# Optimization experiments

Hardware: AMD Instinct MI355X
Metric: run time of the kernel (lower is better)

## Reference

```python
"""Hybrid diffusion / flow-matching backbone block over latent tokens with a context prefix.

DEPTH consecutive layers of one bidirectional hybrid trunk:
  even layers: one combined input projection whose columns feed two parallel head groups,
               [A] S5 complex-diagonal state-space mixer (bidirectional scans, D skip, GLU) and
               [B] multi-head latent attention (low-rank q / kv, decoupled 2-D rotary key);
               the group outputs are concatenated into one output projection.
  odd layers:  one combined input projection feeding
               [C] bidirectional multi-scale retention (chunkwise recurrent, swish gate) and
               [D] grouped-query attention with per-head q/k RMSNorm and 2-D axial rotary;
               outputs concatenated into one output projection.
  every layer: ConvFFN gated MLP (centred width-3 depthwise conv before the activation).
Every sub-layer: pre-RMSNorm + adaLN (shift, scale, gate from SiLU(c) via a per-layer linear),
residual add. Context tokens go through the same weights, are modulated by SiLU(c_ctx) and
read only context tokens; latent tokens read all context and all latent tokens.

Inputs:  x (BATCH, SEQ, D_MODEL), c (BATCH, D_MODEL), ctx (BATCH, CTX_LEN, D_MODEL),
         c_ctx (D_MODEL,), plus per-layer parameters (see setup_inputs).
Output:  latent stream (BATCH, SEQ, D_MODEL) after the final RMSNorm.
"""
import math
import jax
import jax.numpy as jnp
from jax import lax

D_MODEL = 1024
BATCH = 16
SEQ = 2048
DEPTH = 2

GRID_W = 64
CTX_LEN = 256
EPS = 1e-6
ROPE_THETA = 10000.0
Q_BLOCK = 128

S5_WIDTH = D_MODEL // 2
S5_GROUP = 16
S5_GROUPS = S5_WIDTH // S5_GROUP
S5_STATE = 64
MLA_HEADS = 4
MLA_NOPE = 128
MLA_ROPE = 64
MLA_V = 128
MLA_Q_RANK = 3 * D_MODEL // 8
MLA_KV_RANK = D_MODEL // 4
RET_HEADS = 4
RET_DK = 128
RET_DV = 128
RET_CHUNK = 128
GQA_HEADS = 4
GQA_KV_HEADS = 2
GQA_HEAD_DIM = 128
FFN_HIDDEN = ((8 * D_MODEL // 3 + 127) // 128) * 128
CONV_W = 3

AB_SIZES = (S5_WIDTH, MLA_Q_RANK, MLA_KV_RANK, MLA_ROPE)
AB_IN = S5_WIDTH + MLA_Q_RANK + MLA_KV_RANK + MLA_ROPE
AB_OUT = S5_WIDTH + MLA_HEADS * MLA_V
CD_SIZES = (RET_HEADS * RET_DK, RET_HEADS * RET_DK, RET_HEADS * RET_DV, RET_HEADS * RET_DV,
            GQA_HEADS * GQA_HEAD_DIM, GQA_KV_HEADS * GQA_HEAD_DIM, GQA_KV_HEADS * GQA_HEAD_DIM)
CD_IN = 2 * RET_HEADS * RET_DK + 2 * RET_HEADS * RET_DV + (GQA_HEADS + 2 * GQA_KV_HEADS) * GQA_HEAD_DIM
CD_OUT = RET_HEADS * RET_DV + GQA_HEADS * GQA_HEAD_DIM


def rmsnorm(x):
    x32 = x.astype(jnp.float32)
    y = x32 * lax.rsqrt(jnp.mean(x32 * x32, axis=-1, keepdims=True) + EPS)
    return y.astype(x.dtype)


def modulate(h, shift, scale):
    return h * (1.0 + scale) + shift


def heads(t, n_heads):
    return t.reshape(t.shape[:2] + (n_heads, -1))


def split_cols(z, sizes):
    cuts, acc = [], 0
    for s in sizes[:-1]:
        acc += s
        cuts.append(acc)
    return jnp.split(z, cuts, axis=-1)


def rope_tables(rows, cols, dim):
    quarter = dim // 4
    inv = ROPE_THETA ** (-jnp.arange(quarter, dtype=jnp.float32) / quarter)
    ang_r = rows.astype(jnp.float32)[:, None] * inv
    ang_c = cols.astype(jnp.float32)[:, None] * inv
    ang = jnp.concatenate([ang_r, ang_r, ang_c, ang_c], axis=-1)
    return jnp.cos(ang), jnp.sin(ang)


def apply_rope(x, cos, sin):
    r1, r2, c1, c2 = jnp.split(x, 4, axis=-1)
    rot = jnp.concatenate([-r2, r1, -c2, c1], axis=-1)
    return (x * cos[:, None, :] + rot * sin[:, None, :]).astype(x.dtype)


def attend(q, k, v):
    s = jnp.einsum('bqgrd,bkgd->bgrqk', q, k).astype(jnp.float32) * (q.shape[-1] ** -0.5)
    p = jax.nn.softmax(s, axis=-1).astype(v.dtype)
    o = jnp.einsum('bgrqk,bkge->bqgre', p, v)
    return o.reshape(o.shape[:2] + (-1,))


def attend_blocked(q, k, v):
    b, n = q.shape[:2]
    qb = jnp.swapaxes(q.reshape((b, n // Q_BLOCK, Q_BLOCK) + q.shape[2:]), 0, 1)
    o = lax.map(lambda qi: attend(qi, k, v), qb)
    return jnp.swapaxes(o, 0, 1).reshape(b, n, -1)


def zoh_power(ar, ai, k):
    mag = jnp.exp(ar * k)
    return mag * jnp.cos(ai * k), mag * jnp.sin(ai * k)


def s5_discretise(lam_re, lam_im, log_step, b_re, b_im):
    lam_re, lam_im = lam_re.astype(jnp.float32), lam_im.astype(jnp.float32)
    dt = jnp.exp(log_step.astype(jnp.float32))[:, None]
    ar, ai = lam_re * dt, lam_im * dt
    lb_re, lb_im = zoh_power(ar, ai, 1.0)
    den = lam_re * lam_re + lam_im * lam_im
    cf_re = ((lb_re - 1.0) * lam_re + lb_im * lam_im) / den
    cf_im = (lb_im * lam_re - (lb_re - 1.0) * lam_im) / den
    b_re, b_im = b_re.astype(jnp.float32), b_im.astype(jnp.float32)
    bb_re = cf_re[..., None] * b_re - cf_im[..., None] * b_im
    bb_im = cf_re[..., None] * b_im + cf_im[..., None] * b_re
    return ar, ai, bb_re, bb_im


def complex_affine_combine(e1, e2):
    a1r, a1i, b1r, b1i = e1
    a2r, a2i, b2r, b2i = e2
    return (a2r * a1r - a2i * a1i, a2r * a1i + a2i * a1r,
            a2r * b1r - a2i * b1i + b2r, a2r * b1i + a2i * b1r + b2i)


def s5_scan(u, disc, s0):
    ar, ai, bb_re, bb_im = disc
    n = u.shape[1]
    bu_re = jnp.einsum('gph,bngh->bngp', bb_re, u)
    bu_im = jnp.einsum('gph,bngh->bngp', bb_im, u)
    lb_re, lb_im = zoh_power(ar, ai, 1.0)
    a_re = jnp.broadcast_to(lb_re, (1, n) + lb_re.shape)
    a_im = jnp.broadcast_to(lb_im, (1, n) + lb_im.shape)
    _, _, s_re, s_im = lax.associative_scan(complex_affine_combine, (a_re, a_im, bu_re, bu_im), axis=1)
    if s0 is not None:
        k = jnp.arange(1, n + 1, dtype=jnp.float32)[:, None, None]
        p_re, p_im = zoh_power(ar, ai, k)
        s0_re, s0_im = s0[0][:, None], s0[1][:, None]
        s_re, s_im = (s_re + p_re * s0_re - p_im * s0_im,
                      s_im + p_re * s0_im + p_im * s0_re)
    return s_re, s_im


def s5_readout(c_re, c_im, s_re, s_im):
    return (jnp.einsum('ghp,bngp->bngh', c_re.astype(jnp.float32), s_re)
            - jnp.einsum('ghp,bngp->bngh', c_im.astype(jnp.float32), s_im))


def s5_mixer(uc, ux, lam_re, lam_im, log_step, b_re, b_im, c_re, c_im, d_skip, w_glu, b_glu, ctx_out):
    dtype = ux.dtype
    uc32 = uc.astype(jnp.float32).reshape(uc.shape[:2] + (S5_GROUPS, S5_GROUP))
    ux32 = ux.astype(jnp.float32).reshape(ux.shape[:2] + (S5_GROUPS, S5_GROUP))
    d32 = d_skip.astype(jnp.float32)
    yx = d32 * ux32
    yc = d32 * uc32 if ctx_out else None
    for d in range(2):
        flip = (lambda t: jnp.flip(t, axis=1)) if d == 1 else (lambda t: t)
        disc = s5_discretise(lam_re[d], lam_im[d], log_step[d], b_re[d], b_im[d])
        sc_re, sc_im = s5_scan(flip(uc32), disc, None)
        sx_re, sx_im = s5_scan(flip(ux32), disc, (sc_re[:, -1], sc_im[:, -1]))
        yx = yx + flip(s5_readout(c_re[d], c_im[d], sx_re, sx_im))
        if ctx_out:
            yc = yc + flip(s5_readout(c_re[d], c_im[d], sc_re, sc_im))

    def glu(y):
        g = jax.nn.gelu(y.reshape(y.shape[:2] + (S5_WIDTH,)))
        return (g * jax.nn.sigmoid(g @ w_glu.astype(jnp.float32) + b_glu.astype(jnp.float32))).astype(dtype)

    return (glu(yc) if ctx_out else None), glu(yx)


def mla_q(cq, g_q, w_uq, rope):
    q = heads((rmsnorm(cq) * g_q) @ w_uq, MLA_HEADS)
    q_nope, q_rope = q[..., :MLA_NOPE], q[..., MLA_NOPE:]
    if rope is not None:
        q_rope = apply_rope(q_rope, *rope)
    return jnp.concatenate([q_nope, q_rope], axis=-1)[:, :, :, None, :]


def mla_kv(ckv, kr, g_kv, w_ukv, rope):
    kv = heads((rmsnorm(ckv) * g_kv) @ w_ukv, MLA_HEADS)
    k_nope, v = kv[..., :MLA_NOPE], kv[..., MLA_NOPE:]
    kr = kr[:, :, None, :]
    if rope is not None:
        kr = apply_rope(kr, *rope)
    kr = jnp.broadcast_to(kr, k_nope.shape[:3] + (MLA_ROPE,))
    return jnp.concatenate([k_nope, kr], axis=-1), v


def mixer_ab(cn, xn, rope, w_in, w_out, lam_re, lam_im, log_step, b_re, b_im, c_re, c_im, d_skip,
             w_glu, b_glu, g_q, w_uq, g_kv, w_ukv, ctx_out):
    uc, cqc, ckvc, krc = split_cols(cn @ w_in, AB_SIZES)
    ux, cqx, ckvx, krx = split_cols(xn @ w_in, AB_SIZES)
    s5_c, s5_x = s5_mixer(uc, ux, lam_re, lam_im, log_step, b_re, b_im, c_re, c_im, d_skip,
                          w_glu, b_glu, ctx_out)
    kc, vc = mla_kv(ckvc, krc, g_kv, w_ukv, None)
    kx, vx = mla_kv(ckvx, krx, g_kv, w_ukv, rope)
    att_x = attend_blocked(mla_q(cqx, g_q, w_uq, rope),
                           jnp.concatenate([kc, kx], axis=1), jnp.concatenate([vc, vx], axis=1))
    yx = jnp.concatenate([s5_x, att_x], axis=-1) @ w_out
    if not ctx_out:
        return None, yx
    att_c = attend(mla_q(cqc, g_q, w_uq, None), kc, vc)
    return jnp.concatenate([s5_c, att_c], axis=-1) @ w_out, yx


def retention_context_states(k, v, lg):
    L = k.shape[1]
    m = jnp.arange(L, dtype=jnp.float32)[:, None]
    w_f = jnp.exp((L - 1.0 - m) * lg[0])
    w_b = jnp.exp(m * lg[1])
    s_f = jnp.einsum('bmhk,bmhv,mh->bhkv', k, v, w_f)
    s_b = jnp.einsum('bmhk,bmhv,mh->bhkv', k, v, w_b)
    return s_f, s_b


def retention_chunkwise(q, k, v, lg, s0):
    b, n, h, _ = q.shape
    c = RET_CHUNK
    nc = n // c
    i = jnp.arange(c, dtype=jnp.float32)
    dist = i[:, None] - i[None, :]
    inner_decay = jnp.where(dist >= 0, jnp.exp(jnp.maximum(dist, 0.0)[None] * lg[:, None, None]), 0.0)
    q_decay = jnp.exp((i[:, None] + 1.0) * lg)
    k_decay = jnp.exp((c - 1.0 - i)[:, None] * lg)
    chunk_decay = jnp.exp(c * lg)

    def chunks(t):
        return jnp.swapaxes(t.reshape(b, nc, c, h, t.shape[-1]), 0, 1)

    def step(s, qkv):
        qc, kc, vc = qkv
        att = jnp.einsum('bihk,bjhk->bhij', qc, kc) * inner_decay
        o = (jnp.einsum('bhij,bjhv->bihv', att, vc)
             + jnp.einsum('bihk,bhkv->bihv', qc, s) * q_decay[:, :, None])
        s = chunk_decay[:, None, None] * s + jnp.einsum('bjhk,bjhv,jh->bhkv', kc, vc, k_decay)
        return s, o

    _, o = lax.scan(step, s0, (chunks(q), chunks(k), chunks(v)))
    return jnp.swapaxes(o, 0, 1).reshape(b, n, h, -1)


def retention_latent(q, k, v, s_f, s_b, lg):
    fwd = retention_chunkwise(q, k, v, lg[0], s_f)
    bwd = retention_chunkwise(jnp.flip(q, 1), jnp.flip(k, 1), jnp.flip(v, 1), lg[1], s_b)
    return fwd + jnp.flip(bwd, 1)


def retention_context(q, k, v, lg):
    L = q.shape[1]
    m = jnp.arange(L, dtype=jnp.float32)
    dist = m[:, None] - m[None, :]
    dec = (jnp.where(dist >= 0, jnp.exp(jnp.maximum(dist, 0.0)[None] * lg[0][:, None, None]), 0.0)
           + jnp.where(dist <= 0, jnp.exp(jnp.maximum(-dist, 0.0)[None] * lg[1][:, None, None]), 0.0))
    att = jnp.einsum('bihk,bjhk->bhij', q, k) * dec
    return jnp.einsum('bhij,bjhv->bihv', att, v)


def retention_output(o, gate):
    b, n = o.shape[:2]
    return rmsnorm(o).reshape(b, n, -1) * jax.nn.silu(gate.astype(jnp.float32))


def mixer_cd(cn, xn, rope, w_in, w_out, decay_logit, g_q, g_k, ctx_out):
    dtype = xn.dtype
    rq_c, rk_c, rv_c, rg_c, gq_c, gk_c, gv_c = split_cols(cn @ w_in, CD_SIZES)
    rq_x, rk_x, rv_x, rg_x, gq_x, gk_x, gv_x = split_cols(xn @ w_in, CD_SIZES)
    lg = jax.nn.log_sigmoid(decay_logit.astype(jnp.float32))
    k_scale = RET_DK ** -0.5

    def f32(t):
        return t.astype(jnp.float32)

    kc_r = f32(heads(rk_c, RET_HEADS)) * k_scale
    vc_r = f32(heads(rv_c, RET_HEADS))
    s_f, s_b = retention_context_states(kc_r, vc_r, lg)
    qx_r = f32(apply_rope(heads(rq_x, RET_HEADS), *rope))
    kx_r = f32(apply_rope(heads(rk_x, RET_HEADS), *rope)) * k_scale
    vx_r = f32(heads(rv_x, RET_HEADS))
    ret_x = retention_output(retention_latent(qx_r, kx_r, vx_r, s_f, s_b, lg), rg_x)

    def gqa_q(t, rot):
        q = rmsnorm(heads(t, GQA_HEADS)) * g_q
        if rot is not None:
            q = apply_rope(q, *rot)
        return q.reshape(q.shape[:2] + (GQA_KV_HEADS, GQA_HEADS // GQA_KV_HEADS, GQA_HEAD_DIM))

    def gqa_k(t, rot):
        k = rmsnorm(heads(t, GQA_KV_HEADS)) * g_k
        return apply_rope(k, *rot) if rot is not None else k

    kc_g, vc_g = gqa_k(gk_c, None), heads(gv_c, GQA_KV_HEADS)
    att_x = attend_blocked(gqa_q(gq_x, rope),
                           jnp.concatenate([kc_g, gqa_k(gk_x, rope)], axis=1),
                           jnp.concatenate([vc_g, heads(gv_x, GQA_KV_HEADS)], axis=1))
    yx = jnp.concatenate([ret_x.astype(dtype), att_x], axis=-1) @ w_out
    if not ctx_out:
        return None, yx
    qc_r = f32(heads(rq_c, RET_HEADS))
    ret_c = retention_output(retention_context(qc_r, kc_r, vc_r, lg), rg_c)
    att_c = attend(gqa_q(gq_c, None), kc_g, vc_g)
    return jnp.concatenate([ret_c.astype(dtype), att_c], axis=-1) @ w_out, yx


def conv_ffn(h, w_up, conv_w, conv_b, w_down):
    a, g = jnp.split(h @ w_up, 2, axis=-1)
    n = a.shape[1]
    pad = CONV_W // 2
    ap = jnp.pad(a, ((0, 0), (pad, pad), (0, 0)))
    conv = conv_b
    for j in range(CONV_W):
        conv = conv + ap[:, j:j + n] * conv_w[j]
    return (jax.nn.gelu(conv) * g) @ w_down


def setup_inputs(seed: int = 0) -> dict:
    key = jax.random.key(seed)
    ks = iter(jax.random.split(key, 48))

    def nrm(shape, scale):
        return jax.random.normal(next(ks), shape, jnp.float32) * scale

    ne, no = (DEPTH + 1) // 2, DEPTH // 2
    D, F = D_MODEL, FFN_HIDDEN
    gamma0 = 1.0 - 2.0 ** (-5.0 - jnp.arange(RET_HEADS, dtype=jnp.float32))
    decay_logit0 = jnp.log(gamma0) - jnp.log1p(-gamma0)
    return {
        'x': nrm((BATCH, SEQ, D), 1.0),
        'c': nrm((BATCH, D), 1.0),
        'ctx': nrm((BATCH, CTX_LEN, D), 1.0),
        'c_ctx': nrm((D,), 1.0),
        'w_mod': nrm((DEPTH, D, 6 * D), 0.5 * D ** -0.5),
        'b_mod': nrm((DEPTH, 6 * D), 0.02),
        'w_in_ab': nrm((ne, D, AB_IN), D ** -0.5),
        'w_out_ab': nrm((ne, AB_OUT, D), AB_OUT ** -0.5),
        's5_lam_re': -0.5 + nrm((ne, 2, S5_GROUPS, S5_STATE), 0.01),
        's5_lam_im': math.pi * jnp.arange(S5_STATE, dtype=jnp.float32) + nrm((ne, 2, S5_GROUPS, S5_STATE), 0.01),
        's5_log_step': jax.random.uniform(next(ks), (ne, 2, S5_GROUPS), jnp.float32,
                                          math.log(1e-3), math.log(1e-1)),
        's5_b_re': nrm((ne, 2, S5_GROUPS, S5_STATE, S5_GROUP), (2 * S5_GROUP) ** -0.5),
        's5_b_im': nrm((ne, 2, S5_GROUPS, S5_STATE, S5_GROUP), (2 * S5_GROUP) ** -0.5),
        's5_c_re': nrm((ne, 2, S5_GROUPS, S5_GROUP, S5_STATE), S5_STATE ** -0.5),
        's5_c_im': nrm((ne, 2, S5_GROUPS, S5_GROUP, S5_STATE), S5_STATE ** -0.5),
        's5_d': nrm((ne, S5_GROUPS, S5_GROUP), 1.0),
        's5_w_glu': nrm((ne, S5_WIDTH, S5_WIDTH), S5_WIDTH ** -0.5),
        's5_b_glu': nrm((ne, S5_WIDTH), 0.02),
        'mla_g_q': 1.0 + nrm((ne, MLA_Q_RANK), 0.02),
        'mla_w_uq': nrm((ne, MLA_Q_RANK, MLA_HEADS * (MLA_NOPE + MLA_ROPE)), MLA_Q_RANK ** -0.5),
        'mla_g_kv': 1.0 + nrm((ne, MLA_KV_RANK), 0.02),
        'mla_w_ukv': nrm((ne, MLA_KV_RANK, MLA_HEADS * (MLA_NOPE + MLA_V)), MLA_KV_RANK ** -0.5),
        'w_in_cd': nrm((no, D, CD_IN), D ** -0.5),
        'w_out_cd': nrm((no, CD_OUT, D), CD_OUT ** -0.5),
        'ret_decay_logit': decay_logit0 + nrm((no, 2, RET_HEADS), 0.05),
        'gqa_g_q': 1.0 + nrm((no, GQA_HEAD_DIM), 0.02),
        'gqa_g_k': 1.0 + nrm((no, GQA_HEAD_DIM), 0.02),
        'ffn_w_up': nrm((DEPTH, D, 2 * F), D ** -0.5),
        'ffn_conv_w': nrm((DEPTH, CONV_W, F), CONV_W ** -0.5),
        'ffn_conv_b': nrm((DEPTH, F), 0.02),
        'ffn_w_down': nrm((DEPTH, F, D), F ** -0.5),
        'g_final': 1.0 + nrm((D,), 0.02),
    }


def reference(x, c, ctx, c_ctx, w_mod, b_mod, w_in_ab, w_out_ab, s5_lam_re, s5_lam_im, s5_log_step,
              s5_b_re, s5_b_im, s5_c_re, s5_c_im, s5_d, s5_w_glu, s5_b_glu, mla_g_q, mla_w_uq,
              mla_g_kv, mla_w_ukv, w_in_cd, w_out_cd, ret_decay_logit, gqa_g_q, gqa_g_k,
              ffn_w_up, ffn_conv_w, ffn_conv_b, ffn_w_down, g_final):
    n = x.shape[1]
    ROWS = n // GRID_W
    rows = jnp.repeat(jnp.arange(ROWS, dtype=jnp.int32), GRID_W)
    cols = jnp.arange(n, dtype=jnp.int32) % GRID_W
    rope64 = rope_tables(rows, cols, MLA_ROPE)
    rope128 = rope_tables(rows, cols, RET_DK)

    cond_x = jax.nn.silu(c)
    cond_c = jax.nn.silu(c_ctx)
    hx, hc = x, ctx
    for layer in range(DEPTH):
        last = layer == DEPTH - 1
        i = layer // 2
        mx = [m[:, None, :] for m in jnp.split(cond_x @ w_mod[layer] + b_mod[layer], 6, axis=-1)]
        mc = jnp.split(cond_c @ w_mod[layer] + b_mod[layer], 6, axis=-1)
        xn = modulate(rmsnorm(hx), mx[0], mx[1])
        cn = modulate(rmsnorm(hc), mc[0], mc[1])
        if layer % 2 == 0:
            yc, yx = mixer_ab(cn, xn, rope64, w_in_ab[i], w_out_ab[i], s5_lam_re[i], s5_lam_im[i],
                              s5_log_step[i], s5_b_re[i], s5_b_im[i], s5_c_re[i], s5_c_im[i], s5_d[i],
                              s5_w_glu[i], s5_b_glu[i], mla_g_q[i], mla_w_uq[i], mla_g_kv[i],
                              mla_w_ukv[i], not last)
        else:
            yc, yx = mixer_cd(cn, xn, rope128, w_in_cd[i], w_out_cd[i], ret_decay_logit[i],
                              gqa_g_q[i], gqa_g_k[i], not last)
        hx = hx + mx[2] * yx
        xn = modulate(rmsnorm(hx), mx[3], mx[4])
        hx = hx + mx[5] * conv_ffn(xn, ffn_w_up[layer], ffn_conv_w[layer], ffn_conv_b[layer], ffn_w_down[layer])
        if not last:
            hc = hc + mc[2] * yc
            cn = modulate(rmsnorm(hc), mc[3], mc[4])
            hc = hc + mc[5] * conv_ffn(cn, ffn_w_up[layer], ffn_conv_w[layer], ffn_conv_b[layer], ffn_w_down[layer])
    return rmsnorm(hx) * g_final
```

## Files before the change

kernel.hip:

```cpp
#include <hip/hip_runtime.h>
#include <cstdio>
#include <cstdint>

#define LAS __attribute__((address_space(3)))
#define GAS __attribute__((address_space(1)))
typedef unsigned short bf16_t;
typedef short bf16x8 __attribute__((ext_vector_type(8)));
typedef short s16x4 __attribute__((ext_vector_type(4)));
typedef float f32x2 __attribute__((ext_vector_type(2)));
typedef float f32x4 __attribute__((ext_vector_type(4)));
typedef float f32x16 __attribute__((ext_vector_type(16)));
typedef unsigned u32x2 __attribute__((ext_vector_type(2)));
typedef unsigned u32x4 __attribute__((ext_vector_type(4)));
typedef __bf16 bf16x2_t __attribute__((ext_vector_type(2)));

constexpr int TT = 36864;
constexpr int DMODEL = 1024, RB = 2304, NCTX = 256, NLAT = 2048, FFH = 2816, NBLK128 = TT / 128;
constexpr float EPS_N = 1e-6f, LOG2E = 1.4426950408889634f;

__device__ __forceinline__ unsigned pk2(float lo, float hi) { f32x2 v = {lo, hi}; bf16x2_t b = __builtin_convertvector(v, bf16x2_t); return __builtin_bit_cast(unsigned, b); }
__device__ __forceinline__ float bflo(unsigned u) { return __uint_as_float(u << 16); }
__device__ __forceinline__ float bfhi(unsigned u) { return __uint_as_float(u & 0xffff0000u); }
__device__ __forceinline__ float bf1(bf16_t h) { return __uint_as_float(((unsigned)h) << 16); }
__device__ __forceinline__ bf16_t f2bf(float f) { return (bf16_t)(pk2(f, 0.f) & 0xffffu); }
__device__ __forceinline__ void store8(bf16_t* p, const f32x4& a, const f32x4& b) { u32x4 w; w.x = pk2(a[0], a[1]); w.y = pk2(a[2], a[3]); w.z = pk2(b[0], b[1]); w.w = pk2(b[2], b[3]); *(u32x4*)p = w; }
__device__ __forceinline__ float fast_sigmoid(float x) { return __builtin_amdgcn_rcpf(1.f + __builtin_amdgcn_exp2f(-LOG2E * x)); }
__device__ __forceinline__ float gelu_t(float x) { const float u = x + 0.044715f * x * x * x; return x * __builtin_amdgcn_rcpf(1.f + __builtin_amdgcn_exp2f(-2.302208198f * u)); }
__device__ __forceinline__ float silu_t(float x) { return x * fast_sigmoid(x); }
__device__ __forceinline__ float wave_sum64(float v) {
#pragma unroll
  for (int o = 1; o < 64; o <<= 1) v += __shfl_xor(v, o);
  return v;
}

constexpr size_t MiB = 1u << 20;
constexpr size_t WS_CTL = 0, CTL_BYTES = 1 * MiB;
constexpr size_t WS_MODS = 1 * MiB;
constexpr size_t WS_R64C = 2 * MiB, WS_R64S = WS_R64C + 2048 * 32 * 4, WS_R128C = WS_R64S + 2048 * 32 * 4, WS_R128S = WS_R128C + 2048 * 64 * 4;
constexpr size_t WS_S5LAM = 3 * MiB + 512 * 1024, WS_S5BB = WS_S5LAM + 2 * 32 * 64 * 2 * 4, WS_S5CC = WS_S5BB + 2 * 32 * 128 * 16 * 2;
constexpr size_t WS_PS = 5 * MiB;
constexpr size_t WS_EDGE = 11 * MiB, EDGE_ARR = (size_t)NBLK128 * 2 * FFH * 4;
constexpr size_t WS_W = 31 * MiB;
constexpr size_t W_INAB = WS_W, W_OUTAB = W_INAB + 1280 * 1024 * 2, W_GLU = W_OUTAB + 1024 * 1024 * 2, W_UQ = W_GLU + 512 * 512 * 2, W_UKV = W_UQ + 768 * 384 * 2,
                 W_INCD = W_UKV + 1024 * 256 * 2, W_OUTCD = W_INCD + 3072 * 1024 * 2, W_UP = W_OUTCD + 1024 * 1024 * 2, W_DN = W_UP + 2 * (size_t)5632 * 1024 * 2, W_END = W_DN + 2 * (size_t)1024 * 2816 * 2;
static_assert(W_END <= 79 * MiB, "weights");
constexpr size_t WS_HC = 79 * MiB;
constexpr size_t WS_XN = 95 * MiB;
constexpr size_t WS_R = 167 * MiB;
constexpr size_t R_U = WS_R, R_CQ = R_U + (size_t)TT * 512 * 2, R_CKV = R_CQ + (size_t)TT * 384 * 2, R_CAT = WS_R;
constexpr size_t R_Q = WS_R + 81 * MiB, R_K = R_Q + (size_t)TT * 768 * 2, R_V = R_K + (size_t)TT * 768 * 2, R_G = R_V + (size_t)TT * 512 * 2, R_END0 = R_G + (size_t)TT * 512 * 2;
constexpr size_t R_HH = WS_R;
constexpr size_t R_CAT1 = WS_R, R_RK = R_CAT1 + (size_t)TT * 1024 * 2, R_RV = R_RK + (size_t)TT * 512 * 2, R_RG = R_RV + (size_t)TT * 512 * 2, R_GK = R_RG + (size_t)TT * 512 * 2, R_GV = R_GK + (size_t)TT * 256 * 2;
constexpr size_t WS_END = WS_R + 261 * MiB;
static_assert(R_CKV + (size_t)TT * 256 * 2 <= R_Q && R_END0 <= WS_END && R_HH + (size_t)TT * FFH * 2 <= WS_END && R_GV + (size_t)TT * 256 * 2 <= WS_END && WS_END <= 512 * MiB, "ws map");

namespace pg8 {
constexpr int BM = 256, BK = 64, HALF = 128, HTB = HALF * BK * 2, STAGE_BYTES = 8 * HTB, NXCD = 8, WGM = 8;
__host__ __device__ __forceinline__ int lds_byte(int r, int c) { const int st = (r >> 4) * 2 + (c >> 5), rr = r & 15, cc = c & 31, ob = rr * 64 + cc * 2; return st * 1024 + (ob ^ (((ob >> 9) & 1) << 5)); }
__host__ __device__ __forceinline__ void stage_rc(int b, int& R, int& C) { const int st = b / 1024, sb = b % 1024, swz = sb ^ (((sb >> 9) & 1) << 5); R = (st >> 1) * 16 + swz / 64; C = (st & 1) * 32 + (swz % 64) / 2; }
__host__ __device__ __forceinline__ int perm32(int rho) { const int n = rho >> 4, i = rho & 15; return 8 * (i >> 2) + 4 * n + (i & 3); }
struct Unit { int pm, pn; };
struct Gemm { const bf16_t* A; const bf16_t* Bt; int K; };
struct StaticOrder {
    int nM, nN, nwg, G, c;
    __host__ __device__ void init(int nM_, int nN_, int G_, int c_) { nM = nM_; nN = nN_; nwg = nM * nN; G = G_; c = c_; }
    __host__ __device__ bool next(int i, Unit& u) const {
        const long L = (long)i * G + c; if (L >= nwg) return false;
        int wgid = (int)L; { const int q = nwg / NXCD, r = nwg % NXCD, xcd = wgid % NXCD, off = wgid / NXCD; wgid = (xcd < r ? xcd * (q + 1) : r * (q + 1) + (xcd - r) * q) + off; }
        const int nig = WGM * nN, gid = wgid / nig, fm = gid * WGM, gsz = (nM - fm) < WGM ? (nM - fm) : WGM;
        u.pm = fm + ((wgid % nig) % gsz); u.pn = (wgid % nig) / gsz; return true;
    }
};
template <class Epi, class Sched, bool APERM>
__device__ __forceinline__ void gemm_phase(LAS unsigned char* lds, const Gemm g, const Sched& S, const Epi& E) {
    const int tid = threadIdx.x, wid = __builtin_amdgcn_readfirstlane(tid >> 6), lane = tid & 63, wr = wid >> 2, wc = wid & 3, fr = lane & 15, fq = lane >> 4;
    const int K = g.K, nt = K / BK;
    unsigned voffA[2], voffB[2];
#pragma unroll
    for (int i = 0; i < 2; ++i) { int R, C; stage_rc(tid * 16 + i * 8192, R, C); const int Rb = (R & ~31) + perm32(R & 31);
        const int Ra = APERM ? (128 * (R >> 6) + 8 * (R & 15) + ((R >> 4) & 3)) : R;
        voffA[i] = (unsigned)(Ra * K + C) * 2u; voffB[i] = (unsigned)(Rb * K + C) * 2u; }
    const size_t kstep = (size_t)(BK * 2);
    const size_t hstepB = (size_t)HALF * K * 2, hstepA = APERM ? (size_t)4 * K * 2 : hstepB;
    const size_t tstep = (size_t)256 * K * 2;
    const unsigned ldsw = (unsigned)wid * 1024u;
    const int aoff = lds_byte(wr * 64 + fr, fq * 8), boff = lds_byte(wc * 32 + fr, fq * 8);
#define PG8_SA(b, h) (((b) * 2 + (h)) * HTB)
#define PG8_SB(b, h) ((4 + (b) * 2 + (h)) * HTB)
#define PG8_STAGE(bufoff, gbase, voff) do { _Pragma("unroll") for (int _i = 0; _i < 2; ++_i) \
        __builtin_amdgcn_global_load_lds((const unsigned*)((const char*)(gbase) + (voff)[_i]), (LAS unsigned*)(lds + (bufoff) + ldsw + _i * 8192), 16, 0, 0); } while (0)
#define PG8_LDA(dst, b, h) do { _Pragma("unroll") for (int m = 0; m < 4; ++m) _Pragma("unroll") for (int k = 0; k < 2; ++k) dst[m][k] = *(const LAS bf16x8*)(lds + PG8_SA(b, h) + aoff + m * 2048 + k * 1024); } while (0)
#define PG8_LDB(dst, b, h) do { _Pragma("unroll") for (int n = 0; n < 2; ++n) _Pragma("unroll") for (int k = 0; k < 2; ++k) dst[n][k] = *(const LAS bf16x8*)(lds + PG8_SB(b, h) + boff + n * 2048 + k * 1024); } while (0)
#define PG8_MMA(ai, bj, At, Bt) do { __builtin_amdgcn_s_setprio(1); _Pragma("unroll") for (int m = 0; m < 4; ++m) _Pragma("unroll") for (int n = 0; n < 2; ++n) _Pragma("unroll") for (int k = 0; k < 2; ++k) \
        acc[ai][bj][m][n] = __builtin_amdgcn_mfma_f32_16x16x32_bf16(Bt[n][k], At[m][k], acc[ai][bj][m][n], 0, 0, 0); __builtin_amdgcn_s_setprio(0); } while (0)
#define PG8_WAIT_V(n) asm volatile("s_waitcnt vmcnt(" #n ")" ::: "memory")
#define PG8_WAIT_L(n) asm volatile("s_waitcnt lgkmcnt(" #n ")" ::: "memory")
#define PG8_BAR __builtin_amdgcn_s_barrier()
#define PG8_SCHED __builtin_amdgcn_sched_barrier(0)
    Unit cur, nxt; int ui = 0;
    if (!S.next(0, cur)) return;
    f32x4 acc[2][2][4][2];
#pragma unroll
    for (int a = 0; a < 2; ++a)
#pragma unroll
        for (int b = 0; b < 2; ++b)
#pragma unroll
            for (int m = 0; m < 4; ++m)
#pragma unroll
                for (int n = 0; n < 2; ++n) acc[a][b][m][n] = (f32x4){0.f, 0.f, 0.f, 0.f};
    bf16x8 At[4][2], B0[2][2], B1[2][2];
    const char* cA = (const char*)g.A + (size_t)cur.pm * tstep; const char* cB = (const char*)g.Bt + (size_t)cur.pn * tstep;
    PG8_STAGE(PG8_SB(0, 0), cB, voffB); PG8_STAGE(PG8_SB(0, 1), cB + hstepB, voffB); PG8_STAGE(PG8_SA(0, 0), cA, voffA); PG8_STAGE(PG8_SA(0, 1), cA + hstepA, voffA);
    if (wr == 1) PG8_BAR;
    PG8_WAIT_V(2); PG8_BAR;
    PG8_STAGE(PG8_SB(1, 0), cB + kstep, voffB); PG8_STAGE(PG8_SA(1, 0), cA + kstep, voffA); PG8_STAGE(PG8_SB(1, 1), cB + hstepB + kstep, voffB);
    PG8_WAIT_V(6); PG8_BAR;
    for (;;) {
        const bool has_next = S.next(ui + 1, nxt);
        const char* nA = has_next ? (const char*)g.A + (size_t)nxt.pm * tstep : cA; const char* nB = has_next ? (const char*)g.Bt + (size_t)nxt.pn * tstep : cB;
        for (int t = 0; t < nt; t += 2) {
            const bool last = (t == nt - 2);
            const char* a1 = cA + (size_t)(t + 1) * kstep;
            const char* a2 = last ? nA : cA + (size_t)(t + 2) * kstep; const char* b2 = last ? nB : cB + (size_t)(t + 2) * kstep;
            const char* a3 = a2 + kstep; const char* b3 = b2 + kstep;
            PG8_LDB(B0, 0, 0); PG8_LDB(B1, 0, 1); PG8_SCHED; PG8_LDA(At, 0, 0); PG8_STAGE(PG8_SA(1, 1), a1 + hstepA, voffA);
            PG8_WAIT_V(8); PG8_WAIT_L(0); PG8_BAR; PG8_MMA(0, 0, At, B0); PG8_MMA(0, 1, At, B1); PG8_BAR; PG8_SCHED;
            PG8_LDA(At, 0, 1); PG8_STAGE(PG8_SB(0, 0), b2, voffB); PG8_STAGE(PG8_SB(0, 1), b2 + hstepB, voffB); PG8_STAGE(PG8_SA(0, 0), a2, voffA);
            PG8_WAIT_V(8); PG8_WAIT_L(0); PG8_BAR; PG8_MMA(1, 0, At, B0); PG8_MMA(1, 1, At, B1); PG8_BAR; PG8_SCHED;
            PG8_LDB(B0, 1, 0); PG8_LDB(B1, 1, 1); PG8_SCHED; PG8_LDA(At, 1, 0); PG8_STAGE(PG8_SA(0, 1), a2 + hstepA, voffA);
            PG8_WAIT_V(8); PG8_WAIT_L(0); PG8_BAR; PG8_MMA(0, 0, At, B0); PG8_MMA(0, 1, At, B1); PG8_BAR; PG8_SCHED;
            PG8_LDA(At, 1, 1); PG8_STAGE(PG8_SB(1, 0), b3, voffB); PG8_STAGE(PG8_SB(1, 1), b3 + hstepB, voffB); PG8_STAGE(PG8_SA(1, 0), a3, voffA);
            PG8_WAIT_V(8); PG8_WAIT_L(0); PG8_BAR; PG8_MMA(1, 0, At, B0); PG8_MMA(1, 1, At, B1); PG8_BAR; PG8_SCHED;
        }
        if (wr == 0) PG8_BAR;
        E(acc, cur, wr, wc, fr, fq);
        if (!has_next) break;
#pragma unroll
        for (int a = 0; a < 2; ++a)
#pragma unroll
            for (int b = 0; b < 2; ++b)
#pragma unroll
                for (int m = 0; m < 4; ++m)
#pragma unroll
                    for (int n = 0; n < 2; ++n) acc[a][b][m][n] = (f32x4){0.f, 0.f, 0.f, 0.f};
        cur = nxt; cA = nA; cB = nB; ++ui;
        if (wr == 1) PG8_BAR;
    }
    PG8_WAIT_V(0);
    PG8_BAR;
#undef PG8_SA
#undef PG8_SB
#undef PG8_STAGE
#undef PG8_LDA
#undef PG8_LDB
#undef PG8_MMA
#undef PG8_WAIT_V
#undef PG8_WAIT_L
#undef PG8_BAR
#undef PG8_SCHED
}
}
struct MArgs { const float* in[32]; float* out; unsigned char* ws; int ph_lo, ph_hi; };

struct SchedFull { pg8::StaticOrder so; __device__ __forceinline__ bool next(int i, pg8::Unit& u) const { return so.next(i, u); } };
struct SchedLat {
    pg8::StaticOrder so;
    __device__ __forceinline__ bool next(int i, pg8::Unit& u) const { if (!so.next(i, u)) return false; u.pm = (u.pm >> 3) * 9 + 1 + (u.pm & 7); return true; }
};
struct SchedInCd {
    pg8::StaticOrder so; int G, c;
    __device__ __forceinline__ bool next(int i, pg8::Unit& u) const {
        const int L = i * G + c;
        if (L < 1536) { so.next(i, u); u.pm = (u.pm >> 3) * 9 + 1 + (u.pm & 7); return true; }
        const int L2 = L - 1536; if (L2 >= 96) return false;
        const int q = L2 % 6; u.pm = (L2 / 6) * 9; u.pn = q < 4 ? 2 + q : 6 + q; return true;
    }
};

enum { EK_INAB = 0, EK_Q, EK_KV, EK_GLU, EK_RES, EK_UP, EK_INCD };
template <bool UPK> struct Epi {
    int kind;
    unsigned char* ws;
    LAS float* scr;
    const float* hin_c; const float* hin_l; float* hout_c; float* hout_l; const float* gate;
    const float* cw; const float* cb;
    const float* bglu;
    const float* gq; const float* gk;

    __device__ __forceinline__ void operator()(const f32x4 (&acc)[2][2][4][2], const pg8::Unit& u, int wr, int wc, int fr, int fq) const {
        const int jt = u.pm % 9, bb = u.pm / 9; const bool lat = jt != 0;
        const int rloc0 = wr * 64 + fr;
        if (!UPK && kind == EK_INAB) {
            bf16_t* U = (bf16_t*)(ws + R_U); bf16_t* CQ = (bf16_t*)(ws + R_CQ); bf16_t* CKV = (bf16_t*)(ws + R_CKV); bf16_t* Kb = (bf16_t*)(ws + R_K);
            float* PS = (float*)(ws + WS_PS); const float* cs = (const float*)(ws + WS_R64C); const float* sn = (const float*)(ws + WS_R64S);
#pragma unroll
            for (int bj = 0; bj < 2; ++bj) {
                const int cbase = u.pn * 256 + bj * 128 + wc * 32;
                if (cbase >= 1216) continue;
                const int c0 = cbase + 8 * fq;
#pragma unroll
                for (int ai = 0; ai < 2; ++ai)
#pragma unroll
                    for (int m = 0; m < 4; ++m) {
                        const int rl = ai * 128 + m * 16 + rloc0; const size_t row = (size_t)u.pm * 256 + rl;
                        f32x4 v0 = acc[ai][bj][m][0], v1 = acc[ai][bj][m][1];
                        if (cbase < 512) store8(U + row * 512 + c0, v0, v1);
                        else if (cbase < 1152) {
                            float s = (v0[0] * v0[0] + v0[1] * v0[1]) + (v0[2] * v0[2] + v0[3] * v0[3]) + (v1[0] * v1[0] + v1[1] * v1[1]) + (v1[2] * v1[2] + v1[3] * v1[3]);
                            s += __shfl_xor(s, 16); s += __shfl_xor(s, 32);
                            if (fq == 0) PS[row * 40 + (cbase >> 5)] = s;
                            if (cbase < 896) store8(CQ + row * 384 + (c0 - 512), v0, v1); else store8(CKV + row * 256 + (c0 - 896), v0, v1);
                        } else {
                            const int wcc = (cbase - 1152) >> 5;
                            if (lat) {
                                const int t = (jt - 1) * 256 + rl;
                                const f32x4 ca = *(const f32x4*)(cs + t * 32 + wcc * 16 + 8 * (fq & 1)), cb2 = *(const f32x4*)(cs + t * 32 + wcc * 16 + 8 * (fq & 1) + 4);
                                const f32x4 sa = *(const f32x4*)(sn + t * 32 + wcc * 16 + 8 * (fq & 1)), sb2 = *(const f32x4*)(sn + t * 32 + wcc * 16 + 8 * (fq & 1) + 4);
                                f32x4 p0, p1;
#pragma unroll
                                for (int j = 0; j < 4; ++j) { p0[j] = __shfl_xor(v0[j], 32); p1[j] = __shfl_xor(v1[j], 32); }
                                const float sg = (fq < 2) ? -1.f : 1.f;
#pragma unroll
                                for (int j = 0; j < 4; ++j) { v0[j] = v0[j] * ca[j] + sg * p0[j] * sa[j]; v1[j] = v1[j] * cb2[j] + sg * p1[j] * sb2[j]; }
                            }
#pragma unroll
                            for (int h = 0; h < 4; ++h) store8(Kb + row * 768 + h * 192 + 128 + wcc * 32 + 8 * fq, v0, v1);
                        }
                    }
            }
        } else if (!UPK && (kind == EK_Q || kind == EK_KV)) {
            const float* PS = (const float*)(ws + WS_PS);
            bf16_t* Q = (bf16_t*)(ws + R_Q); const float* cs = (const float*)(ws + WS_R64C); const float* sn = (const float*)(ws + WS_R64S);
            bf16_t* Kb = (bf16_t*)(ws + R_K); bf16_t* Vb = (bf16_t*)(ws + R_V);
#pragma unroll
            for (int ai = 0; ai < 2; ++ai)
#pragma unroll
                for (int m = 0; m < 4; ++m) {
                    const int rl = ai * 128 + m * 16 + rloc0; const size_t row = (size_t)u.pm * 256 + rl; float rsc;
                    if (kind == EK_Q) { const f32x4 a = *(const f32x4*)(PS + row * 40 + 16), b = *(const f32x4*)(PS + row * 40 + 20), c = *(const f32x4*)(PS + row * 40 + 24);
                        const float s = ((a[0] + a[1]) + (a[2] + a[3])) + ((b[0] + b[1]) + (b[2] + b[3])) + ((c[0] + c[1]) + (c[2] + c[3])); rsc = rsqrtf(s * (1.f / 384.f) + EPS_N); }
                    else { const f32x4 a = *(const f32x4*)(PS + row * 40 + 28), b = *(const f32x4*)(PS + row * 40 + 32);
                        const float s = ((a[0] + a[1]) + (a[2] + a[3])) + ((b[0] + b[1]) + (b[2] + b[3])); rsc = rsqrtf(s * (1.f / 256.f) + EPS_N); }
#pragma unroll
                    for (int bj = 0; bj < 2; ++bj) {
                        f32x4 v0 = acc[ai][bj][m][0] * rsc, v1 = acc[ai][bj][m][1] * rsc;
                        if (kind == EK_Q) {
                            const int cbase = u.pn * 256 + bj * 128 + wc * 32, d0 = cbase % 192; const bool rp = d0 >= 128; const int wcc = (d0 - 128) >> 5;
                            if (rp && lat) {
                                const int t = (jt - 1) * 256 + rl; const int to = t * 32 + wcc * 16 + 8 * (fq & 1); const float sg = (fq < 2) ? -1.f : 1.f;
                                { const f32x4 ca = *(const f32x4*)(cs + to), sa = *(const f32x4*)(sn + to);
#pragma unroll
                                  for (int j = 0; j < 4; ++j) { const float pp = __shfl_xor(v0[j], 32); v0[j] = v0[j] * ca[j] + sg * pp * sa[j]; } }
                                { const f32x4 ca = *(const f32x4*)(cs + to + 4), sa = *(const f32x4*)(sn + to + 4);
#pragma unroll
                                  for (int j = 0; j < 4; ++j) { const float pp = __shfl_xor(v1[j], 32); v1[j] = v1[j] * ca[j] + sg * pp * sa[j]; } }
                            }
                            store8(Q + row * 768 + cbase + 8 * fq, v0, v1);
                        } else {
                            if (bj == 0) store8(Kb + row * 768 + u.pn * 192 + wc * 32 + 8 * fq, v0, v1); else store8(Vb + row * 512 + u.pn * 128 + wc * 32 + 8 * fq, v0, v1);
                        }
                    }
                    __builtin_amdgcn_sched_barrier(0);
                }
        } else if (!UPK && kind == EK_GLU) {
            const bf16_t* G = (const bf16_t*)(ws + R_G); bf16_t* CAT = (bf16_t*)(ws + R_CAT);
#pragma unroll
            for (int bj = 0; bj < 2; ++bj) {
                const int c0 = u.pn * 256 + bj * 128 + wc * 32 + 8 * fq; const f32x4 b0 = *(const f32x4*)(bglu + c0), b1 = *(const f32x4*)(bglu + c0 + 4);
#pragma unroll
                for (int ai = 0; ai < 2; ++ai)
#pragma unroll
                    for (int m = 0; m < 4; ++m) { const size_t row = (size_t)u.pm * 256 + ai * 128 + m * 16 + rloc0;
                        const u32x4 gw = *(const u32x4*)(G + row * 512 + c0); f32x4 v0 = acc[ai][bj][m][0] + b0, v1 = acc[ai][bj][m][1] + b1;
                        v0[0] = bflo(gw.x) * fast_sigmoid(v0[0]); v0[1] = bfhi(gw.x) * fast_sigmoid(v0[1]); v0[2] = bflo(gw.y) * fast_sigmoid(v0[2]); v0[3] = bfhi(gw.y) * fast_sigmoid(v0[3]);
                        v1[0] = bflo(gw.z) * fast_sigmoid(v1[0]); v1[1] = bfhi(gw.z) * fast_sigmoid(v1[1]); v1[2] = bflo(gw.w) * fast_sigmoid(v1[2]); v1[3] = bfhi(gw.w) * fast_sigmoid(v1[3]);
                        store8(CAT + row * 1024 + c0, v0, v1); }
            }
        } else if (!UPK && kind == EK_RES) {
            const float* hi_ = lat ? hin_l + ((size_t)bb * NLAT + (jt - 1) * 256) * DMODEL : hin_c + (size_t)bb * NCTX * DMODEL;
            float* ho_ = lat ? hout_l + ((size_t)bb * NLAT + (jt - 1) * 256) * DMODEL : hout_c + (size_t)bb * NCTX * DMODEL;
            const float* gt = gate + (size_t)(lat ? bb : 16) * 6144;
#pragma unroll
            for (int bj = 0; bj < 2; ++bj) {
                const int c0 = u.pn * 256 + bj * 128 + wc * 32 + 8 * fq; const f32x4 g0 = *(const f32x4*)(gt + c0), g1 = *(const f32x4*)(gt + c0 + 4);
#pragma unroll
                for (int ai = 0; ai < 2; ++ai)
#pragma unroll
                    for (int m = 0; m < 4; ++m) { const size_t off = (size_t)(ai * 128 + m * 16 + rloc0) * DMODEL + c0;
                        const f32x4 h0 = *(const f32x4*)(hi_ + off), h1 = *(const f32x4*)(hi_ + off + 4);
                        *(f32x4*)(ho_ + off) = h0 + g0 * acc[ai][bj][m][0]; *(f32x4*)(ho_ + off + 4) = h1 + g1 * acc[ai][bj][m][1]; }
            }
        } else if (UPK) {
            bf16_t* HH = (bf16_t*)(ws + R_HH); float* EP = (float*)(ws + WS_EDGE); float* EG = EP + EDGE_ARR / 4; float* EA = EG + EDGE_ARR / 4;
            const int jc = u.pn * 128 + wc * 32 + 8 * fq;
            float w0[8], w1[8], w2[8], cbv[8], pvv[8], nxx[8];
#pragma unroll
            for (int c = 0; c < 8; ++c) { w0[c] = cw[jc + c]; w1[c] = cw[FFH + jc + c]; w2[c] = cw[2 * FFH + jc + c]; cbv[c] = cb[jc + c];
                const float pv_ = __shfl_up(acc[1][0][3][c >> 2][c & 3], 1, 16), nx_ = __shfl_down(acc[0][0][0][c >> 2][c & 3], 1, 16);
                pvv[c] = fr == 0 ? 0.f : pv_; nxx[c] = fr == 15 ? 0.f : nx_; }
            const size_t tok0 = (size_t)u.pm * 256 + wr * 128 + 8 * fr; const int blk = 2 * u.pm + wr;
#pragma unroll
            for (int ai = 0; ai < 2; ++ai)
#pragma unroll
                for (int m = 0; m < 4; ++m) {
                    const int idx = 4 * ai + m; float hv[8], av[8], gv[8];
#pragma unroll
                    for (int c = 0; c < 8; ++c) { const int n = c >> 2, jj = c & 3;
                        const float cur = acc[ai][0][m][n][jj];
                        const float prev = idx == 0 ? pvv[c] : (m > 0 ? acc[ai][0][m - 1][n][jj] : acc[0][0][3][n][jj]);
                        const float next = idx == 7 ? nxx[c] : (m < 3 ? acc[ai][0][m + 1][n][jj] : acc[1][0][0][n][jj]);
                        const float cv = cbv[c] + w0[c] * prev + w1[c] * cur + w2[c] * next;
                        av[c] = cur; gv[c] = acc[ai][1][m][n][jj]; hv[c] = cv; }
                    const bool edge0 = (idx == 0 && fr == 0), edge1 = (idx == 7 && fr == 15);
                    if (edge0 || edge1) { const size_t eo = ((size_t)blk * 2 + (edge1 ? 1 : 0)) * FFH + jc;
#pragma unroll
                        for (int c = 0; c < 8; ++c) { EP[eo + c] = hv[c]; EG[eo + c] = gv[c]; EA[eo + c] = av[c]; }
                    } else { f32x4 o0, o1;
#pragma unroll
                        for (int c = 0; c < 4; ++c) { o0[c] = gelu_t(hv[c]) * gv[c]; o1[c] = gelu_t(hv[4 + c]) * gv[4 + c]; }
                        store8(HH + (tok0 + idx) * FFH + jc, o0, o1); }
                }
        } else if (!UPK && kind == EK_INCD) {
            const int pn = u.pn; const int grp = pn < 2 ? 0 : pn < 4 ? 1 : pn < 6 ? 2 : pn < 8 ? 3 : pn < 10 ? 4 : pn == 10 ? 5 : 6;
            const bool roped = (grp == 0 || grp == 1 || grp == 4 || grp == 5), hnorm = (grp == 4 || grp == 5);
            bf16_t* CAT1 = (bf16_t*)(ws + R_CAT1); const float* cs = (const float*)(ws + WS_R128C); const float* sn = (const float*)(ws + WS_R128S);
            float rs[2][2][4];
            if (hnorm) {
#pragma unroll
                for (int bj = 0; bj < 2; ++bj)
#pragma unroll
                    for (int ai = 0; ai < 2; ++ai)
#pragma unroll
                        for (int m = 0; m < 4; ++m) { const f32x4 v0 = acc[ai][bj][m][0], v1 = acc[ai][bj][m][1];
                            float s = (v0[0] * v0[0] + v0[1] * v0[1]) + (v0[2] * v0[2] + v0[3] * v0[3]) + (v1[0] * v1[0] + v1[1] * v1[1]) + (v1[2] * v1[2] + v1[3] * v1[3]);
                            s += __shfl_xor(s, 16); s += __shfl_xor(s, 32);
                            if (fq == 0) scr[(((wr * 2 + bj) * 8 + ai * 4 + m) * 16 + fr) * 4 + wc] = s; }
                asm volatile("s_waitcnt lgkmcnt(0)" ::: "memory"); __builtin_amdgcn_s_barrier(); asm volatile("" ::: "memory");
#pragma unroll
                for (int bj = 0; bj < 2; ++bj)
#pragma unroll
                    for (int ai = 0; ai < 2; ++ai)
#pragma unroll
                        for (int m = 0; m < 4; ++m) { const f32x4 p = *(const LAS f32x4*)(scr + (((wr * 2 + bj) * 8 + ai * 4 + m) * 16 + fr) * 4);
                            rs[bj][ai][m] = rsqrtf(((p[0] + p[1]) + (p[2] + p[3])) * (1.f / 128.f) + EPS_N); }
                asm volatile("s_waitcnt lgkmcnt(0)" ::: "memory"); __builtin_amdgcn_s_barrier(); asm volatile("" ::: "memory");
            }
            const int dloc = 32 * wc + 8 * fq;
            bf16_t* dbase; int dld;
            if (grp == 0) { dbase = CAT1; dld = 1024; } else if (grp == 1) { dbase = (bf16_t*)(ws + R_RK); dld = 512; } else if (grp == 2) { dbase = (bf16_t*)(ws + R_RV); dld = 512; }
            else if (grp == 3) { dbase = (bf16_t*)(ws + R_RG); dld = 512; } else if (grp == 4) { dbase = CAT1 + 512; dld = 1024; } else if (grp == 5) { dbase = (bf16_t*)(ws + R_GK); dld = 256; } else { dbase = (bf16_t*)(ws + R_GV); dld = 256; }
            float gw[8];
            if (hnorm) {
#pragma unroll
                for (int c = 0; c < 8; ++c) { const int dp = dloc + c, orig = (dp & 64) + ((dp & 1) ? 32 : 0) + ((dp & 63) >> 1); gw[c] = (grp == 4 ? gq : gk)[orig]; }
            }
#pragma unroll
            for (int bj = 0; bj < 2; ++bj) {
                const int hh = (grp >= 5) ? bj : (pn & 1) * 2 + bj;
#pragma unroll
                for (int ai = 0; ai < 2; ++ai)
#pragma unroll
                    for (int m = 0; m < 4; ++m) {
                        const int rl = ai * 128 + m * 16 + rloc0; const size_t row = (size_t)u.pm * 256 + rl;
                        f32x4 v0 = acc[ai][bj][m][0], v1 = acc[ai][bj][m][1];
                        if (hnorm) { const float r = rs[bj][ai][m];
#pragma unroll
                            for (int c = 0; c < 4; ++c) { v0[c] = v0[c] * r * gw[c]; v1[c] = v1[c] * r * gw[4 + c]; } }
                        if (grp == 1) { v0 = v0 * 0.08838834764831845f; v1 = v1 * 0.08838834764831845f; }
                        if (roped && lat) {
                            const int t = (jt - 1) * 256 + rl; const int ti = t * 64 + 32 * (wc >> 1) + 16 * (wc & 1) + 4 * fq;
                            const f32x4 c4 = *(const f32x4*)(cs + ti), s4 = *(const f32x4*)(sn + ti);
                            f32x4 o0, o1;
                            o0[0] = v0[0] * c4[0] - v0[1] * s4[0]; o0[1] = v0[1] * c4[0] + v0[0] * s4[0]; o0[2] = v0[2] * c4[1] - v0[3] * s4[1]; o0[3] = v0[3] * c4[1] + v0[2] * s4[1];
                            o1[0] = v1[0] * c4[2] - v1[1] * s4[2]; o1[1] = v1[1] * c4[2] + v1[0] * s4[2]; o1[2] = v1[2] * c4[3] - v1[3] * s4[3]; o1[3] = v1[3] * c4[3] + v1[2] * s4[3];
                            v0 = o0; v1 = o1;
                        }
                        bf16_t* dst = dbase + row * dld + 128 * hh + dloc;
                        store8(dst, v0, v1);
                    }
            }
        }
    }
};
namespace att {
constexpr int NW = 8, QBLK = 32, KVBLK = 64;
constexpr float THR = 0.f;
#define SBAR() __builtin_amdgcn_sched_barrier(0)
__device__ __forceinline__ int crow(int r, int hi) { return (r & 3) + 8 * (r >> 2) + 4 * hi; }
__device__ __forceinline__ int v_st(int k, int c) { const int kk = (k & ~0xC) | ((k & 4) << 1) | ((k & 8) >> 1); return ((kk >> 3) * 4 + (c >> 5)) * 512 + ((kk & 7) * 32 + (c & 31)) * 2; }
__device__ __forceinline__ int v_rd_base(int lane) { return ((lane & 3) << 3) | (((lane >> 2) & 3) << 6) | (((lane >> 4) & 1) << 5) | (((lane >> 5) & 1) << 8); }
constexpr int v_rd_off(int d0, int ks, int half) { return d0 * 512 + ks * 4096 + half * 2048; }
template <int OFF> __device__ __forceinline__ s16x4 tr_read(int vb) { s16x4 r; asm volatile("ds_read_b64_tr_b16 %0, %1 offset:%2" : "=&v"(r) : "v"(vb), "i"(OFF) : "memory"); return r; }
template <int D0> __device__ __forceinline__ void pv_one(f32x16& od, int vb, bf16x8 pa0, bf16x8 pa1, bf16x8 pa2, bf16x8 pa3) {
  const s16x4 l0 = tr_read<v_rd_off(D0, 0, 0)>(vb), h0 = tr_read<v_rd_off(D0, 0, 1)>(vb), l1 = tr_read<v_rd_off(D0, 1, 0)>(vb), h1 = tr_read<v_rd_off(D0, 1, 1)>(vb);
  const s16x4 l2 = tr_read<v_rd_off(D0, 2, 0)>(vb), h2 = tr_read<v_rd_off(D0, 2, 1)>(vb), l3 = tr_read<v_rd_off(D0, 3, 0)>(vb), h3 = tr_read<v_rd_off(D0, 3, 1)>(vb);
  asm volatile("s_waitcnt lgkmcnt(0)" ::: "memory"); SBAR();
#define PK(L, H) (bf16x8){L[0], L[1], L[2], L[3], H[0], H[1], H[2], H[3]}
  od = __builtin_amdgcn_mfma_f32_32x32x16_bf16(pa0, PK(l0, h0), od, 0, 0, 0);
  od = __builtin_amdgcn_mfma_f32_32x32x16_bf16(pa1, PK(l1, h1), od, 0, 0, 0);
  od = __builtin_amdgcn_mfma_f32_32x32x16_bf16(pa2, PK(l2, h2), od, 0, 0, 0);
  od = __builtin_amdgcn_mfma_f32_32x32x16_bf16(pa3, PK(l3, h3), od, 0, 0, 0);
#undef PK
}
__device__ __forceinline__ void pv_d0(f32x16* o, int vb, bf16x8 pa0, bf16x8 pa1, bf16x8 pa2, bf16x8 pa3) {
  pv_one<0>(o[0], vb, pa0, pa1, pa2, pa3); pv_one<1>(o[1], vb, pa0, pa1, pa2, pa3); pv_one<2>(o[2], vb, pa0, pa1, pa2, pa3); pv_one<3>(o[3], vb, pa0, pa1, pa2, pa3);
}
__device__ __forceinline__ void pack_p(const f32x16& p0, const f32x16& p1, bf16x8& pa0, bf16x8& pa1, bf16x8& pa2, bf16x8& pa3) {
#define PK4(P, BASE, OUT) do { unsigned a0 = pk2(P[BASE + 0], P[BASE + 1]), a1 = pk2(P[BASE + 2], P[BASE + 3]);   \
    unsigned b0 = pk2(P[BASE + 4], P[BASE + 5]), b1 = pk2(P[BASE + 6], P[BASE + 7]);                              \
    auto r0 = __builtin_amdgcn_permlane32_swap(a0, b0, false, false); auto r1 = __builtin_amdgcn_permlane32_swap(a1, b1, false, false); \
    u32x4 w = {r0[0], r1[0], r0[1], r1[1]}; OUT = __builtin_bit_cast(bf16x8, w); } while (0)
  PK4(p0, 0, pa0); PK4(p0, 8, pa1); PK4(p1, 0, pa2); PK4(p1, 8, pa3);
#undef PK4
}
template <int DQK>
__device__ __forceinline__ void partialSM(f32x16& p0, f32x16& p1, float& m_reg, float& mn, float& alpha) {
  constexpr float SCALE = DQK == 128 ? 0.088388347648318440f : 0.072168783648703220f;
  constexpr float C = SCALE * LOG2E;
  float pmax = p0[0];
#pragma unroll
  for (int r = 1; r < 16; ++r) pmax = fmaxf(pmax, p0[r]);
#pragma unroll
  for (int r = 0; r < 16; ++r) pmax = fmaxf(pmax, p1[r]);
  { auto rr = __builtin_amdgcn_permlane32_swap(__float_as_uint(pmax), __float_as_uint(pmax), false, false);
    pmax = fmaxf(__uint_as_float(rr[0]), __uint_as_float(rr[1])); }
  if (__builtin_expect(__all(pmax - m_reg <= THR / SCALE), 1)) { mn = m_reg; alpha = 1.f; }
  else { mn = fmaxf(m_reg, pmax); alpha = __builtin_amdgcn_exp2f((m_reg - mn) * C); m_reg = mn; }
  const float mnC = -mn * C;
#pragma unroll
  for (int r = 0; r < 16; ++r) p0[r] = fmaf(p0[r], C, mnC);
#pragma unroll
  for (int r = 0; r < 16; ++r) p1[r] = fmaf(p1[r], C, mnC);
#pragma unroll
  for (int r = 0; r < 16; ++r) p0[r] = __builtin_amdgcn_exp2f(p0[r]);
}
__device__ __forceinline__ void finishSM(f32x16& p0, f32x16& p1, float alpha, float& l_reg, bf16x8& pa0, bf16x8& pa1, bf16x8& pa2, bf16x8& pa3) {
#pragma unroll
  for (int r = 0; r < 16; ++r) p1[r] = __builtin_amdgcn_exp2f(p1[r]);
  float ps = 0;
#pragma unroll
  for (int r = 0; r < 16; ++r) ps += p0[r];
#pragma unroll
  for (int r = 0; r < 16; ++r) ps += p1[r];
  { auto rr = __builtin_amdgcn_permlane32_swap(__float_as_uint(ps), __float_as_uint(ps), false, false);
    ps = __uint_as_float(rr[0]) + __uint_as_float(rr[1]); }
  l_reg = l_reg * alpha + ps;
  pack_p(p0, p1, pa0, pa1, pa2, pa3);
}
__device__ __forceinline__ void ret_weights(f32x16& p0, f32x16& p1, int kind, float dnb  , float lf2, float lb2) {
  if (kind == 0) {
    const float a = lf2 * dnb;
#pragma unroll
    for (int r = 0; r < 16; ++r) { const float c = (float)((r & 3) + 8 * (r >> 2));
      p0[r] *= __builtin_amdgcn_exp2f(fmaf(-lf2, c, a)); p1[r] *= __builtin_amdgcn_exp2f(fmaf(-lf2, c + 32.f, a)); }
  } else if (kind == 1) {
    const float a = -lb2 * dnb;
#pragma unroll
    for (int r = 0; r < 16; ++r) { const float c = (float)((r & 3) + 8 * (r >> 2));
      p0[r] *= __builtin_amdgcn_exp2f(fmaf(lb2, c, a)); p1[r] *= __builtin_amdgcn_exp2f(fmaf(lb2, c + 32.f, a)); }
  } else if (kind == 2) {
#pragma unroll
    for (int r = 0; r < 16; ++r) { const float c = (float)((r & 3) + 8 * (r >> 2));
      const float d0 = dnb - c, d1 = dnb - c - 32.f;
      const float w0 = (d0 >= 0.f ? __builtin_amdgcn_exp2f(lf2 * d0) : 0.f) + (d0 <= 0.f ? __builtin_amdgcn_exp2f(-lb2 * d0) : 0.f);
      const float w1 = (d1 >= 0.f ? __builtin_amdgcn_exp2f(lf2 * d1) : 0.f) + (d1 <= 0.f ? __builtin_amdgcn_exp2f(-lb2 * d1) : 0.f);
      p0[r] *= w0; p1[r] *= w1; }
  } else {
#pragma unroll
    for (int r = 0; r < 16; ++r) { const float c = (float)((r & 3) + 8 * (r >> 2));
      const float d0 = dnb - c, d1 = dnb - c - 32.f;
      p0[r] *= __builtin_amdgcn_exp2f(lf2 * d0) + __builtin_amdgcn_exp2f(lb2 * (2304.f - d0));
      p1[r] *= __builtin_amdgcn_exp2f(lf2 * d1) + __builtin_amdgcn_exp2f(lb2 * (2304.f - d1)); }
  }
}

template <int DQK> struct Shm { static constexpr int V = KVBLK * 128 * 2, K = KVBLK * DQK * 2, WSO = 2 * V + 2 * K, TOTAL = WSO + NW * 64 * 4; };

template <int DQK, int MODE, int SDEPTH, int ldq, int ldk, int ldv, int ldo, int ldg>
__device__ __forceinline__ void attn_unit(const bf16_t* Qb, const bf16_t* __restrict__ Kh, const bf16_t* __restrict__ Vh, bf16_t* Ob, int seq, char* lds,
                                          int n0, float lf2, float lb2, const bf16_t* Gb) {
  using SH = Shm<DQK>;
  constexpr int ND = DQK / 16, NKC = DQK / 8, KPT = DQK / 64, NLD = 2 + KPT;
#define KSWZ(row, colB) ((row) * (DQK * 2) + ((colB) ^ (((row) & 7) << 4)))
  int tid_ = threadIdx.x; asm volatile("" : "+v"(tid_));
  const int tid = tid_, wid = tid >> 6, lane = tid & 63, r32 = lane & 31, hi = lane >> 5;
  char* V_lds = lds; char* K_lds = lds + 2 * SH::V;
  float* ws = (float*)(lds + SH::WSO) + wid * 64; float* li_l = ws; float* al_l = ws + 32;
  float m_reg = -1e30f, l_reg = 0; f32x16 o[4] = {}; bf16x8 qr[ND];
  const bf16_t* Qw = Qb + (long)(wid * QBLK + r32) * ldq + hi * 8;
#pragma unroll
  for (int d0 = 0; d0 < ND; ++d0) qr[d0] = *reinterpret_cast<const bf16x8*>(Qw + d0 * 16);
  const int sr = tid >> 4, sc = (tid & 15) * 8, vst0 = v_st(sr, sc), vst1 = v_st(32 + sr, sc);
  int krow[KPT], kcol[KPT];
#pragma unroll
  for (int i = 0; i < KPT; ++i) { const int id = tid + 512 * i; krow[i] = id / NKC; kcol[i] = (id % NKC) * 8; }
  const int vb0 = (int)(uintptr_t)V_lds + v_rd_base(lane);
  struct { bf16x8 vs0, vs1, ks[KPT]; } sr_[SDEPTH == 0 ? 1 : SDEPTH];
  constexpr int SE = 0, SO = SDEPTH == 2 ? 1 : 0;
#define SLOAD(i, k0) do { sr_[i].vs0 = *reinterpret_cast<const bf16x8*>(&Vh[(long)((k0) + sr) * ldv + sc]); sr_[i].vs1 = *reinterpret_cast<const bf16x8*>(&Vh[(long)((k0) + 32 + sr) * ldv + sc]); \
    _Pragma("unroll") for (int q_ = 0; q_ < KPT; ++q_) sr_[i].ks[q_] = *reinterpret_cast<const bf16x8*>(&Kh[(long)((k0) + krow[q_]) * ldk + kcol[q_]]); } while (0)
#define SWRITE(b, i) do { *(bf16x8*)(V_lds + (b) * SH::V + vst0) = sr_[i].vs0; *(bf16x8*)(V_lds + (b) * SH::V + vst1) = sr_[i].vs1; \
    _Pragma("unroll") for (int q_ = 0; q_ < KPT; ++q_) *(bf16x8*)(K_lds + (b) * SH::K + KSWZ(krow[q_], kcol[q_] * 2)) = sr_[i].ks[q_]; } while (0)
#define SWAIT() do { if constexpr (SDEPTH == 1) asm volatile("s_waitcnt vmcnt(0)" ::: "memory"); else if constexpr (NLD == 4) asm volatile("s_waitcnt vmcnt(4)" ::: "memory"); else asm volatile("s_waitcnt vmcnt(5)" ::: "memory"); } while (0)
#define RESC(a) do { if (__any((a) < 1.f)) { if (hi == 0) al_l[r32] = (a); asm volatile("s_waitcnt lgkmcnt(0)" ::: "memory"); \
    _Pragma("unroll") for (int d = 0; d < 4; ++d) _Pragma("unroll") for (int r = 0; r < 16; ++r) o[d][r] *= al_l[crow(r, hi)]; } } while (0)
#define QKT(P0, P1, Kbuf) do { P0 = f32x16{}; P1 = f32x16{}; _Pragma("unroll") for (int d0 = 0; d0 < ND; ++d0) { const int cb = (d0 * 16 + hi * 8) * 2; \
    const bf16x8 b0 = *reinterpret_cast<const bf16x8*>((Kbuf) + KSWZ(r32, cb)); const bf16x8 b1 = *reinterpret_cast<const bf16x8*>((Kbuf) + KSWZ(32 + r32, cb)); \
    P0 = __builtin_amdgcn_mfma_f32_32x32x16_bf16(b0, qr[d0], P0, 0, 0, 0); P1 = __builtin_amdgcn_mfma_f32_32x32x16_bf16(b1, qr[d0], P1, 0, 0, 0); } } while (0)
  const int qb4 = n0 >> 6;
  const float nlane = (float)(n0 + wid * QBLK + r32 - 4 * hi);
#define TKIND(tj) ((tj) < 4 ? 3 : ((tj) - 4 < qb4 ? 0 : ((tj) - 4 >= qb4 + 4 ? 1 : 2)))
#define PART(P0, P1, tj, MN, AL) do { if constexpr (MODE == 0) partialSM<DQK>(P0, P1, m_reg, MN, AL); else ret_weights(P0, P1, TKIND(tj), nlane - (float)(64 * (tj) - 256), lf2, lb2); } while (0)
#define FIN(P0, P1, AL) do { if constexpr (MODE == 0) finishSM(P0, P1, AL, l_reg, pa0, pa1, pa2, pa3); else pack_p(P0, P1, pa0, pa1, pa2, pa3); } while (0)
  f32x16 pA0, pA1, pB0, pB1; float mnA = 0.f, mnB = 0.f, alA = 1.f, alB = 1.f; bf16x8 pa0, pa1, pa2, pa3; const int NT = seq / KVBLK;
  if constexpr (SDEPTH == 0) {
    SLOAD(0, 0); asm volatile("s_waitcnt vmcnt(0)" ::: "memory"); SWRITE(0, 0); __syncthreads();
#pragma unroll 1
    for (int j = 0; j < NT; ++j) {
      const int bsel = j & 1;
      if (j + 1 < NT) SLOAD(0, (j + 1) * KVBLK);
      SBAR(); QKT(pA0, pA1, K_lds + bsel * SH::K);
      PART(pA0, pA1, j, mnA, alA);
      if constexpr (MODE == 0) RESC(alA);
      FIN(pA0, pA1, alA); SBAR();
      pv_d0(o, vb0 + bsel * SH::V, pa0, pa1, pa2, pa3);
      if (j + 1 < NT) { asm volatile("s_waitcnt vmcnt(0)" ::: "memory"); SWRITE(bsel ^ 1, 0); }
      __syncthreads();
    }
  } else {
    SLOAD(SE, 0); asm volatile("s_waitcnt vmcnt(0)" ::: "memory"); SWRITE(0, SE); __syncthreads();
    QKT(pA0, pA1, K_lds); PART(pA0, pA1, 0, mnA, alA);
    SLOAD(SO, KVBLK); if constexpr (SDEPTH == 2) { if (2 < NT) SLOAD(SE, 2 * KVBLK); }
    SWAIT(); SWRITE(1, SO); __syncthreads();
#pragma unroll 1
    for (int j = 1; j + 1 < NT; j += 2) {
      SBAR(); QKT(pB0, pB1, K_lds + SH::K);
      FIN(pA0, pA1, alA); SBAR();
      SLOAD(SO, (j + SDEPTH) * KVBLK); SBAR();
      pv_d0(o, vb0, pa0, pa1, pa2, pa3); PART(pB0, pB1, j, mnB, alB);
      __syncthreads(); SWAIT(); SWRITE(0, SE);
      if constexpr (MODE == 0) RESC(alB);
      __syncthreads();
      SBAR(); QKT(pA0, pA1, K_lds);
      FIN(pB0, pB1, alB); SBAR();
      if (SDEPTH == 1 || j + 3 < NT) SLOAD(SE, (j + 1 + SDEPTH) * KVBLK); SBAR();
      pv_d0(o, vb0 + SH::V, pa0, pa1, pa2, pa3); PART(pA0, pA1, j + 1, mnA, alA);
      __syncthreads(); SWAIT(); SWRITE(1, SO);
      if constexpr (MODE == 0) RESC(alA);
      __syncthreads();
    }
    SBAR(); QKT(pB0, pB1, K_lds + SH::K);
    FIN(pA0, pA1, alA); SBAR();
    pv_d0(o, vb0, pa0, pa1, pa2, pa3); PART(pB0, pB1, NT - 1, mnB, alB);
    __syncthreads();
    if constexpr (MODE == 0) RESC(alB);
    FIN(pB0, pB1, alB); SBAR();
    pv_d0(o, vb0 + SH::V, pa0, pa1, pa2, pa3);
  }
  bf16_t* Ow = Ob + (long)(wid * QBLK) * ldo;
  if constexpr (MODE == 0) {
    if (hi == 0) li_l[r32] = l_reg; asm volatile("s_waitcnt lgkmcnt(0)" ::: "memory");
    float rli[16];
#pragma unroll
    for (int r = 0; r < 16; ++r) rli[r] = __builtin_amdgcn_rcpf(li_l[crow(r, hi)]);
#pragma unroll
    for (int r = 0; r < 16; ++r) { const int orow = crow(r, hi);
#pragma unroll
      for (int d0 = 0; d0 < 4; ++d0) Ow[(long)orow * ldo + d0 * 32 + r32] = f2bf(o[d0][r] * rli[r]);
      SBAR(); }
  } else {
    const bf16_t* Gw = Gb + (long)(wid * QBLK) * ldg;
#pragma unroll
    for (int r = 0; r < 16; ++r) {
      float ss = (o[0][r] * o[0][r] + o[1][r] * o[1][r]) + (o[2][r] * o[2][r] + o[3][r] * o[3][r]);
#pragma unroll
      for (int off = 1; off < 32; off <<= 1) ss += __shfl_xor(ss, off);
      const float rs = rsqrtf(ss * (1.f / 128.f) + EPS_N); const int orow = crow(r, hi);
#pragma unroll
      for (int d0 = 0; d0 < 4; ++d0) { const float g = bf1(Gw[(long)orow * ldg + d0 * 32 + r32]); Ow[(long)orow * ldo + d0 * 32 + r32] = f2bf(o[d0][r] * rs * silu_t(g)); }
      SBAR();
    }
  }
  __syncthreads();
#undef KSWZ
#undef SLOAD
#undef SWRITE
#undef SWAIT
#undef RESC
#undef QKT
#undef TKIND
#undef PART
#undef FIN
}
#undef SBAR
}
constexpr int NWAVES = 8;
constexpr int RING_BYTES = 131072, SCR_OFF = RING_BYTES, MISC_OFF = SCR_OFF + 8192, LDS_BYTES = 147456;

__device__ __forceinline__ void s5_wave(unsigned char* ws, const float* dskip_all, int g, int b, LAS unsigned char* lw, int lane) {
  const bf16_t* U = (const bf16_t*)(ws + R_U); bf16_t* G = (bf16_t*)(ws + R_G); float* YP = (float*)(ws + WS_XN);
  const float* LAM = (const float*)(ws + WS_S5LAM); const bf16_t* BB = (const bf16_t*)(ws + WS_S5BB); const bf16_t* CC = (const bf16_t*)(ws + WS_S5CC);
  const int col = lane & 31, hi = lane >> 5, h16 = lane & 15, q4 = lane >> 4;
  bf16x8 bbf[4], bbb[4], ccf[2][4];
#pragma unroll
  for (int j = 0; j < 4; ++j) { bbf[j] = *(const bf16x8*)(BB + ((size_t)(0 * 32 + g) * 128 + 32 * j + col) * 16 + 8 * hi); bbb[j] = *(const bf16x8*)(BB + ((size_t)(1 * 32 + g) * 128 + 32 * j + col) * 16 + 8 * hi); }
#pragma unroll
  for (int c = 0; c < 2; ++c)
#pragma unroll
    for (int ks = 0; ks < 4; ++ks) ccf[c][ks] = *(const bf16x8*)(CC + ((size_t)(c * 32 + g) * 16 + h16) * 128 + 32 * ks + 8 * q4);
  const float l0r = LAM[((hi * 32 + g) * 64 + col) * 2], l0i = LAM[((hi * 32 + g) * 64 + col) * 2 + 1], l1r = LAM[((hi * 32 + g) * 64 + 32 + col) * 2], l1i = LAM[((hi * 32 + g) * 64 + 32 + col) * 2 + 1];
  const float dsk = dskip_all[g * 16 + h16];
  float s0r = 0.f, s0i = 0.f, s1r = 0.f, s1i = 0.f;
  const int rho = lane & 31, chain_r = (rho >> 2) & 1, tok_r = (rho & 3) + 4 * (rho >> 3);
  const size_t rowb = (size_t)b * RB;
#define S5_POS(chain, sig) ((chain) ? ((sig) < 256 ? 255 - (sig) : 2559 - (sig)) : (sig))
  bf16x8 ua; { const int pos = S5_POS(chain_r, tok_r); ua = *(const bf16x8*)(U + (rowb + pos) * 512 + 16 * g + 8 * hi); }
  for (int s = 0; s < 144; ++s) {
    const bf16x8 zero = {0, 0, 0, 0, 0, 0, 0, 0};
    const bf16x8 a1 = chain_r ? zero : ua, a2 = chain_r ? ua : zero;
    if (s + 1 < 144) { const int pos = S5_POS(chain_r, 16 * (s + 1) + tok_r); ua = *(const bf16x8*)(U + (rowb + pos) * 512 + 16 * g + 8 * hi); }
    f32x16 acc[4];
#pragma unroll
    for (int j = 0; j < 4; ++j) { acc[j] = __builtin_amdgcn_mfma_f32_32x32x16_bf16(a1, bbf[j], f32x16{}, 0, 0, 0); acc[j] = __builtin_amdgcn_mfma_f32_32x32x16_bf16(a2, bbb[j], acc[j], 0, 0, 0); }
    LAS unsigned char* lc = lw + hi * (16 * 272);
#pragma unroll
    for (int r = 0; r < 16; ++r) {
      const float n0r = l0r * s0r - l0i * s0i + acc[0][r], n0i = l0r * s0i + l0i * s0r + acc[1][r]; s0r = n0r; s0i = n0i;
      const float n1r = l1r * s1r - l1i * s1i + acc[2][r], n1i = l1r * s1i + l1i * s1r + acc[3][r]; s1r = n1r; s1i = n1i;
      *(LAS unsigned*)(lc + r * 272 + col * 4) = pk2(s0r, s0i); *(LAS unsigned*)(lc + r * 272 + 128 + col * 4) = pk2(s1r, s1i);
    }
    asm volatile("s_waitcnt lgkmcnt(0)" ::: "memory");
    f32x4 y[2];
#pragma unroll
    for (int c = 0; c < 2; ++c) { y[c] = (f32x4){0.f, 0.f, 0.f, 0.f};
#pragma unroll
      for (int ks = 0; ks < 4; ++ks) { const bf16x8 af = *(const LAS bf16x8*)(lw + c * (16 * 272) + h16 * 272 + (32 * ks + 8 * q4) * 2);
        y[c] = __builtin_amdgcn_mfma_f32_16x16x32_bf16(af, ccf[c][ks], y[c], 0, 0, 0); } }
    const bool second = (s >= 8 && s < 16) || s >= 80;
    if (second) asm volatile("s_waitcnt vmcnt(0)" ::: "memory");
#pragma unroll
    for (int c = 0; c < 2; ++c)
#pragma unroll
      for (int rg = 0; rg < 4; ++rg) { const int sig = 16 * s + 4 * q4 + rg, pos = S5_POS(c, sig);
        float* yp = YP + (((size_t)b * 32 + g) * RB + pos) * 16 + h16;
        if (!second) *yp = y[c][rg];
        else { const float other = __hip_atomic_load(yp, __ATOMIC_RELAXED, __HIP_MEMORY_SCOPE_AGENT); const size_t gi = (rowb + pos) * 512 + 16 * g + h16;
          const float tot = y[c][rg] + other + dsk * bf1(U[gi]); G[gi] = f2bf(gelu_t(tot)); } }
    asm volatile("s_waitcnt lgkmcnt(0)" ::: "memory");
  }
#undef S5_POS
}

#define XB_TMO      128
#define XB_XCNT(j)  (256  + 64 * (j))
#define XB_XSUB(j)  (1280 + 64 * (j))
#define XB_XGEN(j)  (2304 + 64 * (j))
#define XB_TOP      3328
#define XB_TOPGEN   3392
#define XB_SPIN_CAP (1u << 22)
__device__ __forceinline__ unsigned xb_ld(unsigned* p)              { return __hip_atomic_load(p, __ATOMIC_RELAXED, __HIP_MEMORY_SCOPE_AGENT); }
__device__ __forceinline__ unsigned xb_add(unsigned* p, unsigned v) { return __hip_atomic_fetch_add(p, v, __ATOMIC_RELAXED, __HIP_MEMORY_SCOPE_AGENT); }
__device__ __forceinline__ unsigned xb_xcc_id() { return (unsigned)__builtin_amdgcn_s_getreg((3 << 11) | 20) & 0xFu; }
#define XB_SPIN(cond, bar) do { unsigned _sp = 0; while (cond) { __builtin_amdgcn_s_sleep(1); \
    if ((++_sp & 255u) == 0u) { if (xb_ld(&(bar)[XB_TMO])) break; if (_sp > XB_SPIN_CAP) { atomicAdd(&(bar)[XB_TMO], 1u); break; } } } } while (0)
struct XcdBarrier { unsigned* bar; unsigned x; volatile LAS unsigned* st; };
__device__ __forceinline__ XcdBarrier xcd_barrier_post(unsigned* bar, volatile LAS unsigned* st) {
    XcdBarrier b; b.bar = bar; b.x = xb_xcc_id(); b.st = st;
    if (threadIdx.x == 0) (void)xb_add(&bar[XB_XCNT(b.x)], 1u);
    return b;
}
__device__ __forceinline__ void xcd_barrier_complete(unsigned* bar, unsigned x, unsigned& nloc, unsigned& nx) {
    const unsigned G = gridDim.x * gridDim.y * gridDim.z;
    unsigned sum, cnt, mine, sp = 0u;
    for (;;) {
        sum = 0u; cnt = 0u; mine = 0u;
#pragma unroll
        for (unsigned j = 0; j < 16; ++j) { const unsigned c = xb_ld(&bar[XB_XCNT(j)]); sum += c; cnt += (c > 0u) ? 1u : 0u; mine = (j == x) ? c : mine; }
        if (sum == G) break;
        __builtin_amdgcn_s_sleep(1);
        if ((++sp & 255u) == 0u) { if (xb_ld(&bar[XB_TMO])) break; if (sp > XB_SPIN_CAP) { atomicAdd(&bar[XB_TMO], 1u); break; } }
    }
    nloc = mine > 0u ? mine : 1u; nx = cnt > 0u ? cnt : 1u;
}
__device__ __forceinline__ void xcd_barrier(const XcdBarrier& b) {
    asm volatile("s_waitcnt vmcnt(0)" ::: "memory");
    __syncthreads();
    if (threadIdx.x == 0) {
        unsigned* bar = b.bar;
        __builtin_amdgcn_s_waitcnt(0);
        unsigned nloc = b.st[0], nx = b.st[1];
        if (nloc == 0u) { xcd_barrier_complete(bar, b.x, nloc, nx); b.st[0] = nloc; b.st[1] = nx; }
        const unsigned old = xb_add(&bar[XB_XSUB(b.x)], 1u);
        const unsigned gen = old / nloc;
        if (old + 1u == (gen + 1u) * nloc) {
            __builtin_amdgcn_fence(__ATOMIC_RELEASE, "agent");
            asm volatile("s_waitcnt vmcnt(0)" ::: "memory");
            const unsigned og = xb_add(&bar[XB_TOP], 1u);
            const unsigned tg = og / nx;
            if (og + 1u == (tg + 1u) * nx) xb_add(&bar[XB_TOPGEN], 1u);
            else XB_SPIN(xb_ld(&bar[XB_TOPGEN]) == tg, bar);
            __builtin_amdgcn_fence(__ATOMIC_ACQUIRE, "agent");
            xb_add(&bar[XB_XGEN(b.x)], 1u);
            asm volatile("s_waitcnt vmcnt(0)" ::: "memory");
        } else {
            XB_SPIN(xb_ld(&bar[XB_XGEN(b.x)]) == gen, bar);
            __builtin_amdgcn_fence(__ATOMIC_ACQUIRE, "agent");
            asm volatile("s_waitcnt vmcnt(0)" ::: "memory");
        }
    }
    __syncthreads();
}

__device__ __forceinline__ int wt_src(int map, int n, int Nsrc) {
  if (map == 1) { const bool roped = (n < 1024) || (n >= 2048 && n < 2816); if (!roped) return n; const int hb = n & ~127, dp = n & 127; return hb + (dp & 64) + ((dp & 1) ? 32 : 0) + ((dp & 63) >> 1); }
  if (map == 2) { const int pn = n >> 8, bj = (n >> 7) & 1, jj = n & 127; return bj * FFH + 128 * pn + jj; }
  return n < Nsrc ? n : -1;
}
__device__ __forceinline__ void wt_item(const float* W, int K, int Nsrc, int Ndst, bf16_t* WT, int map, const float* kscale, LAS float* scr, int item, int lane) {
  const int nblk = Ndst / 32, kb = item / nblk, nb = item % nblk, k0 = 64 * kb, n0 = 32 * nb;
  const int src = wt_src(map, n0 + (lane & 31), Nsrc);
#pragma unroll 8
  for (int i = 0; i < 32; ++i) { const int kk = 2 * i + (lane >> 5); float v = src >= 0 ? W[(size_t)(k0 + kk) * Nsrc + src] : 0.f; if (kscale) v *= kscale[k0 + kk]; scr[kk * 33 + (lane & 31)] = v; }
  asm volatile("s_waitcnt lgkmcnt(0)" ::: "memory");
  const int c = lane & 7;
#pragma unroll
  for (int j = 0; j < 4; ++j) { const int n = (lane >> 3) + 8 * j; const LAS float* s = scr + (8 * c) * 33 + n;
    u32x4 o; o.x = pk2(s[0 * 33], s[1 * 33]); o.y = pk2(s[2 * 33], s[3 * 33]); o.z = pk2(s[4 * 33], s[5 * 33]); o.w = pk2(s[6 * 33], s[7 * 33]);
    *(u32x4*)(WT + (size_t)(n0 + n) * K + k0 + 8 * c) = o; }
  asm volatile("s_waitcnt lgkmcnt(0)" ::: "memory");
}
__device__ __forceinline__ const float* hrow_ptr(const float* hc, const float* hl, int row) { const int b = row / RB, pos = row - b * RB; return pos < NCTX ? hc + ((size_t)b * NCTX + pos) * DMODEL : hl + ((size_t)b * NLAT + pos - NCTX) * DMODEL; }

template <int ph> __device__ __forceinline__ void run_phase(const MArgs& a, unsigned char* lds, int tid, int lane, int wave, int G, int bx, int vcu) {
  LAS unsigned char* L = (LAS unsigned char*)lds; unsigned char* ws = a.ws;
  const float* x = a.in[0]; const float* ctx = a.in[2];
  float* MODS = (float*)(ws + WS_MODS); float* HC = (float*)(ws + WS_HC); float* HL = a.out;
  const int gw = vcu * NWAVES + wave, NGW = G * NWAVES;
  if (ph == 0) {
    if (bx < 192) {
      LAS float* cond = (LAS float*)L; LAS float* red = (LAS float*)(L + 17 * 1024 * 4);
      for (int i = tid; i < 17 * 1024; i += NWAVES * 64) { const int r = i >> 10, k = i & 1023; const float v = r < 16 ? a.in[1][r * 1024 + k] : a.in[3][k]; cond[i] = v / (1.f + __expf(-v)); }
      __syncthreads();
      const int l = bx / 96, cc = bx % 96; const float* W = a.in[4] + (size_t)l * 1024 * 6144 + cc * 64 + lane;
      float acc[17];
#pragma unroll
      for (int r = 0; r < 17; ++r) acc[r] = 0.f;
      for (int k = wave * 128; k < wave * 128 + 128; ++k) { const float wv = W[(size_t)k * 6144];
#pragma unroll
        for (int r = 0; r < 17; ++r) acc[r] += cond[r * 1024 + k] * wv; }
#pragma unroll
      for (int r = 0; r < 17; ++r) red[(wave * 17 + r) * 64 + lane] = acc[r];
      __syncthreads();
      for (int i = tid; i < 17 * 64; i += NWAVES * 64) { const int r = i >> 6, c = i & 63; float s = a.in[5][l * 6144 + cc * 64 + c];
#pragma unroll
        for (int w = 0; w < 8; ++w) s += red[(w * 17 + r) * 64 + c];
        MODS[((size_t)l * 17 + r) * 6144 + cc * 64 + c] = s; }
      __syncthreads();
    }
    {
      LAS float* scr = (LAS float*)(L + wave * 16384);
      int base = 0;
#define WT_MAT(Wp, K_, Nsrc_, Ndst_, dst_, map_, ks_) do { const int ni = ((K_) / 64) * ((Ndst_) / 32); int it0 = gw - (base % NGW); if (it0 < 0) it0 += NGW; \
        for (int it = it0; it < ni; it += NGW) wt_item((Wp), (K_), (Nsrc_), (Ndst_), (bf16_t*)(ws + (dst_)), (map_), (ks_), scr, it, lane); base += ni; } while (0)
      WT_MAT(a.in[6], 1024, 1216, 1280, W_INAB, 0, (const float*)nullptr);
      WT_MAT(a.in[7], 1024, 1024, 1024, W_OUTAB, 0, (const float*)nullptr);
      WT_MAT(a.in[16], 512, 512, 512, W_GLU, 0, (const float*)nullptr);
      WT_MAT(a.in[19], 384, 768, 768, W_UQ, 0, a.in[18]);
      WT_MAT(a.in[21], 256, 1024, 1024, W_UKV, 0, a.in[20]);
      WT_MAT(a.in[22], 1024, 3072, 3072, W_INCD, 1, (const float*)nullptr);
      WT_MAT(a.in[23], 1024, 1024, 1024, W_OUTCD, 0, (const float*)nullptr);
      WT_MAT(a.in[27], 1024, 5632, 5632, W_UP, 2, (const float*)nullptr);
      WT_MAT(a.in[27] + (size_t)1024 * 5632, 1024, 5632, 5632, W_UP + (size_t)5632 * 1024 * 2, 2, (const float*)nullptr);
      WT_MAT(a.in[30], 2816, 1024, 1024, W_DN, 0, (const float*)nullptr);
      WT_MAT(a.in[30] + (size_t)2816 * 1024, 2816, 1024, 1024, W_DN + (size_t)1024 * 2816 * 2, 0, (const float*)nullptr);
#undef WT_MAT
    }
    { const int gt = vcu * 512 + tid, NT_ = G * 512;
      float* c64 = (float*)(ws + WS_R64C); float* s64 = (float*)(ws + WS_R64S); float* c128 = (float*)(ws + WS_R128C); float* s128 = (float*)(ws + WS_R128S);
      for (int i = gt; i < 2048 * 32; i += NT_) { const int t = i >> 5, j = i & 31, ii = j & 15; const float inv = powf(10000.f, -(float)ii / 16.f), pos = j < 16 ? (float)(t >> 6) : (float)(t & 63);
        float sv, cv; sincosf(pos * inv, &sv, &cv); c64[i] = cv; s64[i] = sv; }
      for (int i = gt; i < 2048 * 64; i += NT_) { const int t = i >> 6, j = i & 63, ii = j & 31; const float inv = powf(10000.f, -(float)ii / 32.f), pos = j < 32 ? (float)(t >> 6) : (float)(t & 63);
        float sv, cv; sincosf(pos * inv, &sv, &cv); c128[i] = cv; s128[i] = sv; }
      float* LAM = (float*)(ws + WS_S5LAM); bf16_t* BB = (bf16_t*)(ws + WS_S5BB); bf16_t* CC = (bf16_t*)(ws + WS_S5CC);
      for (int i = gt; i < 4096; i += NT_) { const int dg = i >> 6, p = i & 63;
        const float lr = a.in[8][i], li = a.in[9][i], dt = expf(a.in[10][dg]);
        const float ar = lr * dt, ai = li * dt, mag = expf(ar); float sv, cv; sincosf(ai, &sv, &cv); const float er = mag * cv, ei = mag * sv;
        const float den = lr * lr + li * li, cr = ((er - 1.f) * lr + ei * li) / den, ci = (ei * lr - (er - 1.f) * li) / den;
        LAM[i * 2] = er; LAM[i * 2 + 1] = ei;
        const int jr = 2 * (p >> 5), colp = p & 31;
        for (int h = 0; h < 16; ++h) { const float br = a.in[11][(size_t)i * 16 + h], bi = a.in[12][(size_t)i * 16 + h];
          BB[((size_t)dg * 128 + 32 * jr + colp) * 16 + h] = f2bf(cr * br - ci * bi); BB[((size_t)dg * 128 + 32 * (jr + 1) + colp) * 16 + h] = f2bf(cr * bi + ci * br);
          CC[((size_t)dg * 16 + h) * 128 + 2 * p] = f2bf(a.in[13][((size_t)dg * 16 + h) * 64 + p]); CC[((size_t)dg * 16 + h) * 128 + 2 * p + 1] = f2bf(-a.in[14][((size_t)dg * 16 + h) * 64 + p]); }
      }
    }
  } else if (ph == 1 || ph == 6 || ph == 10 || ph == 14) {
    const int l = ph >= 10 ? 1 : 0, which = (ph == 6 || ph == 14) ? 1 : 0; const bool latonly = ph == 14;
    const float* hc = ph == 1 ? ctx : HC; const float* hl = ph == 1 ? x : HL; bf16_t* XN = (bf16_t*)(ws + WS_XN);
    for (int row = gw; row < TT; row += NGW) {
      const int b = row / RB, pos = row - b * RB; if (latonly && pos < NCTX) continue;
      const float* hr = hrow_ptr(hc, hl, row); const float* md = MODS + ((size_t)l * 17 + (pos < NCTX ? 16 : b)) * 6144 + which * 3 * 1024;
      f32x4 v[4]; float ss = 0.f;
#pragma unroll
      for (int j = 0; j < 4; ++j) { v[j] = *(const f32x4*)(hr + lane * 4 + 256 * j); ss += (v[j][0] * v[j][0] + v[j][1] * v[j][1]) + (v[j][2] * v[j][2] + v[j][3] * v[j][3]); }
      const float rs = rsqrtf(wave_sum64(ss) * (1.f / 1024.f) + EPS_N);
#pragma unroll
      for (int j = 0; j < 4; ++j) { const f32x4 sh = *(const f32x4*)(md + lane * 4 + 256 * j), sc = *(const f32x4*)(md + 1024 + lane * 4 + 256 * j);
        const f32x4 o = v[j] * rs * (sc + 1.f) + sh; u32x2 w; w.x = pk2(o[0], o[1]); w.y = pk2(o[2], o[3]); *(u32x2*)(XN + (size_t)row * 1024 + lane * 4 + 256 * j) = w; }
    }
  } else if (ph == 2 || ph == 5 || ph == 7 || ph == 9 || ph == 11 || ph == 13 || ph == 15 || ph == 17) {
    const int l = ph >= 10 ? 1 : 0;
    if (ph == 7 || ph == 15) {
      Epi<true> E{}; E.kind = EK_UP; E.ws = ws; E.scr = (LAS float*)(L + SCR_OFF); E.cw = a.in[28] + (size_t)l * 3 * FFH; E.cb = a.in[29] + (size_t)l * FFH;
      pg8::Gemm g{(const bf16_t*)(ws + WS_XN), (const bf16_t*)(ws + W_UP + (size_t)l * 5632 * 1024 * 2), 1024};
      if (ph == 7) { SchedFull S; S.so.init(144, 22, G, bx); pg8::gemm_phase<Epi<true>, SchedFull, true>(L, g, S, E); }
      else { SchedLat S; S.so.init(128, 22, G, bx); pg8::gemm_phase<Epi<true>, SchedLat, true>(L, g, S, E); }
    } else {
      Epi<false> E{}; E.ws = ws; E.scr = (LAS float*)(L + SCR_OFF);
      if (ph == 2) { E.kind = EK_INAB; pg8::Gemm g{(const bf16_t*)(ws + WS_XN), (const bf16_t*)(ws + W_INAB), 1024}; SchedFull S; S.so.init(144, 5, G, bx); pg8::gemm_phase<Epi<false>, SchedFull, false>(L, g, S, E); }
      else if (ph == 11) { E.kind = EK_INCD; E.gq = a.in[25]; E.gk = a.in[26]; pg8::Gemm g{(const bf16_t*)(ws + WS_XN), (const bf16_t*)(ws + W_INCD), 1024};
        SchedInCd S; S.so.init(128, 12, G, bx); S.G = G; S.c = bx; pg8::gemm_phase<Epi<false>, SchedInCd, false>(L, g, S, E); }
      else {
        E.kind = EK_RES; const int which = (ph == 9 || ph == 17) ? 1 : 0; E.gate = MODS + (size_t)l * 17 * 6144 + (which * 3 + 2) * 1024;
        E.hin_c = ph == 5 ? ctx : HC; E.hin_l = ph == 5 ? x : HL; E.hout_c = HC; E.hout_l = HL;
        if (ph == 5) { pg8::Gemm g{(const bf16_t*)(ws + R_CAT), (const bf16_t*)(ws + W_OUTAB), 1024}; SchedFull S; S.so.init(144, 4, G, bx); pg8::gemm_phase<Epi<false>, SchedFull, false>(L, g, S, E); }
        else if (ph == 9) { pg8::Gemm g{(const bf16_t*)(ws + R_HH), (const bf16_t*)(ws + W_DN), 2816}; SchedFull S; S.so.init(144, 4, G, bx); pg8::gemm_phase<Epi<false>, SchedFull, false>(L, g, S, E); }
        else if (ph == 13) { pg8::Gemm g{(const bf16_t*)(ws + R_CAT1), (const bf16_t*)(ws + W_OUTCD), 1024}; SchedLat S; S.so.init(128, 4, G, bx); pg8::gemm_phase<Epi<false>, SchedLat, false>(L, g, S, E); }
        else { pg8::Gemm g{(const bf16_t*)(ws + R_HH), (const bf16_t*)(ws + W_DN + (size_t)1024 * 2816 * 2), 2816}; SchedLat S; S.so.init(128, 4, G, bx); pg8::gemm_phase<Epi<false>, SchedLat, false>(L, g, S, E); }
      }
    }
  } else if (ph == 3) {
    if (bx < 64) { const int id = bx * 8 + wave; s5_wave(ws, a.in[15], id & 31, id >> 5, L + wave * 8704, lane); }
    else {
      Epi<false> E{}; E.ws = ws; E.scr = (LAS float*)(L + SCR_OFF);
      { E.kind = EK_Q; pg8::Gemm g{(const bf16_t*)(ws + R_CQ), (const bf16_t*)(ws + W_UQ), 384}; SchedFull S; S.so.init(144, 3, G - 64, bx - 64); pg8::gemm_phase<Epi<false>, SchedFull, false>(L, g, S, E); }
      { E.kind = EK_KV; pg8::Gemm g{(const bf16_t*)(ws + R_CKV), (const bf16_t*)(ws + W_UKV), 256}; SchedFull S; S.so.init(144, 4, G - 64, bx - 64); pg8::gemm_phase<Epi<false>, SchedFull, false>(L, g, S, E); }
    }
  } else if (ph == 4) {
    const bf16_t* Q = (const bf16_t*)(ws + R_Q); const bf16_t* Kb = (const bf16_t*)(ws + R_K); const bf16_t* Vb = (const bf16_t*)(ws + R_V); bf16_t* CAT = (bf16_t*)(ws + R_CAT);
#pragma unroll 1
    for (int k = 0; k < 2; ++k) { const int u = vcu + 256 * k, bh = u >> 3, qb = u & 7, b = bh >> 2, h = bh & 3; const size_t r0 = (size_t)b * RB + NCTX + 256 * qb;
      att::attn_unit<192, 0, 0, 768, 768, 512, 1024, 0>(Q + r0 * 768 + 192 * h, Kb + (size_t)b * RB * 768 + 192 * h, Vb + (size_t)b * RB * 512 + 128 * h, CAT + r0 * 1024 + 512 + 128 * h, RB, (char*)lds, 0, 0.f, 0.f, nullptr); }
    if (vcu >= 64 && vcu < 128) { const int bh = vcu - 64, b = bh >> 2, h = bh & 3; const size_t r0 = (size_t)b * RB;
      att::attn_unit<192, 0, 0, 768, 768, 512, 1024, 0>(Q + r0 * 768 + 192 * h, Kb + r0 * 768 + 192 * h, Vb + r0 * 512 + 128 * h, CAT + r0 * 1024 + 512 + 128 * h, NCTX, (char*)lds, 0, 0.f, 0.f, nullptr); }
    Epi<false> E{}; E.ws = ws; E.scr = (LAS float*)(L + SCR_OFF); E.kind = EK_GLU; E.bglu = a.in[17];
    pg8::Gemm g{(const bf16_t*)(ws + R_G), (const bf16_t*)(ws + W_GLU), 512}; SchedFull S; S.so.init(144, 2, G, bx); pg8::gemm_phase<Epi<false>, SchedFull, false>(L, g, S, E);
  } else if (ph == 8 || ph == 16) {
    const int l = ph == 16 ? 1 : 0; const float* cw = a.in[28] + (size_t)l * 3 * FFH; bf16_t* HH = (bf16_t*)(ws + R_HH);
    const float* EP = (const float*)(ws + WS_EDGE); const float* EG = EP + EDGE_ARR / 4; const float* EA = EG + EDGE_ARR / 4;
    for (int i = vcu * 512 + tid; i < NBLK128 * 2 * FFH; i += G * 512) { const int j = i % FFH, be = i / FFH, e = be & 1, blk = be >> 1, bi = blk % 18;
      if (l == 1 && bi < 2) continue;
      float cv = EP[i];
      if (e == 0) { if (!(bi == 0 || bi == 2)) cv += cw[j] * EA[((size_t)(blk - 1) * 2 + 1) * FFH + j]; }
      else { if (!(bi == 1 || bi == 17)) cv += cw[2 * FFH + j] * EA[((size_t)(blk + 1) * 2 + 0) * FFH + j]; }
      HH[((size_t)blk * 128 + (e ? 127 : 0)) * FFH + j] = f2bf(gelu_t(cv) * EG[i]); }
  } else if (ph == 12) {
    bf16_t* CAT1 = (bf16_t*)(ws + R_CAT1); const bf16_t* RK = (const bf16_t*)(ws + R_RK); const bf16_t* RV = (const bf16_t*)(ws + R_RV); const bf16_t* RG = (const bf16_t*)(ws + R_RG);
    const bf16_t* GK = (const bf16_t*)(ws + R_GK); const bf16_t* GV = (const bf16_t*)(ws + R_GV);
#pragma unroll 1
    for (int k = 0; k < 2; ++k) { const int u = vcu + 256 * k, bh = u >> 3, qb = u & 7, b = bh >> 2, h = bh & 3; const size_t r0 = (size_t)b * RB + NCTX + 256 * qb, rb = (size_t)b * RB;
      att::attn_unit<128, 0, 1, 1024, 256, 256, 1024, 0>(CAT1 + r0 * 1024 + 512 + 128 * h, GK + rb * 256 + 128 * (h >> 1), GV + rb * 256 + 128 * (h >> 1), CAT1 + r0 * 1024 + 512 + 128 * h, RB, (char*)lds, 0, 0.f, 0.f, nullptr); }
#pragma unroll 1
    for (int k = 0; k < 2; ++k) { const int u = vcu + 256 * k, bh = u >> 3, qb = u & 7, b = bh >> 2, h = bh & 3; const size_t r0 = (size_t)b * RB + NCTX + 256 * qb, rb = (size_t)b * RB;
      const float dl_f = a.in[24][h], dl_b = a.in[24][4 + h]; const float lf2 = __uint_as_float(__builtin_amdgcn_readfirstlane(__float_as_uint(-log1pf(expf(-dl_f)) * LOG2E))), lb2 = __uint_as_float(__builtin_amdgcn_readfirstlane(__float_as_uint(-log1pf(expf(-dl_b)) * LOG2E)));
      att::attn_unit<128, 1, 0, 1024, 512, 512, 1024, 512>(CAT1 + r0 * 1024 + 128 * h, RK + rb * 512 + 128 * h, RV + rb * 512 + 128 * h, CAT1 + r0 * 1024 + 128 * h, RB, (char*)lds, 256 * qb, lf2, lb2, RG + r0 * 512 + 128 * h); }
  } else if (ph == 18) {
    const float* gf = a.in[31];
    for (int row = gw; row < 16 * NLAT; row += NGW) { float* hr = HL + (size_t)row * 1024;
      f32x4 v[4]; float ss = 0.f;
#pragma unroll
      for (int j = 0; j < 4; ++j) { v[j] = *(const f32x4*)(hr + lane * 4 + 256 * j); ss += (v[j][0] * v[j][0] + v[j][1] * v[j][1]) + (v[j][2] * v[j][2] + v[j][3] * v[j][3]); }
      const float rs = rsqrtf(wave_sum64(ss) * (1.f / 1024.f) + EPS_N);
#pragma unroll
      for (int j = 0; j < 4; ++j) *(f32x4*)(hr + lane * 4 + 256 * j) = v[j] * rs * *(const f32x4*)(gf + lane * 4 + 256 * j); }
  }
}

__global__ void __launch_bounds__(NWAVES * 64, 2) mega_fwd(MArgs a) {
  extern __shared__ __attribute__((aligned(16))) unsigned char lds[];
  LAS unsigned char* L = (LAS unsigned char*)lds;
  volatile LAS unsigned* MISC = (volatile LAS unsigned*)(L + MISC_OFF);
  const int tid = threadIdx.x, lane = tid & 63, wave = __builtin_amdgcn_readfirstlane(tid >> 6);
  const int G = gridDim.x, bx = blockIdx.x, vcu = (G % 8 == 0) ? (bx % 8) * (G / 8) + bx / 8 : bx;
  for (int u = tid; u < 64; u += NWAVES * 64) MISC[u] = 0u;
  __syncthreads();
  XcdBarrier bar; bar.bar = (unsigned*)(a.ws + WS_CTL) + 4096; bar.x = 0; bar.st = nullptr;
  const int lo = a.ph_lo, hi = a.ph_hi;
  if (hi - lo > 1) bar = xcd_barrier_post((unsigned*)(a.ws + WS_CTL) + 4096, MISC + 8);
#define RUN(k) do { if (lo <= (k) && (k) < hi) { run_phase<k>(a, lds, tid, lane, wave, G, bx, vcu); if ((k) + 1 < hi) xcd_barrier(bar); } } while (0)
  RUN(0); RUN(1); RUN(2); RUN(3); RUN(4); RUN(5); RUN(6); RUN(7); RUN(8); RUN(9); RUN(10); RUN(11); RUN(12); RUN(13); RUN(14); RUN(15); RUN(16); RUN(17); RUN(18);
#undef RUN
}

#ifndef MK_SINGLE
#define MK_SINGLE 0
#endif
static void mk_launch(void* const* d_in, void* d_out, void* d_ws, hipStream_t stream) {
  static int ok = 0;
  if (!ok) { if (hipFuncSetAttribute((const void*)mega_fwd, hipFuncAttributeMaxDynamicSharedMemorySize, LDS_BYTES) != hipSuccess) { fprintf(stderr, "hipFuncSetAttribute failed\n"); return; } ok = 1; }
  (void)hipMemsetAsync((char*)d_ws + WS_CTL, 0, CTL_BYTES, stream);
  MArgs a{}; for (int i = 0; i < 32; ++i) a.in[i] = (const float*)d_in[i]; a.out = (float*)d_out; a.ws = (unsigned char*)d_ws;
  if (MK_SINGLE) { a.ph_lo = 0; a.ph_hi = 19; hipLaunchKernelGGL(mega_fwd, dim3(256), dim3(512), LDS_BYTES, stream, a); }
  else for (int p = 0; p < 19; ++p) { a.ph_lo = p; a.ph_hi = p + 1; hipLaunchKernelGGL(mega_fwd, dim3(256), dim3(512), LDS_BYTES, stream, a); }
}
extern "C" void kernel_launch(void* const* d_in, const int* in_sizes, int n_in, void* d_out, int out_size, void* d_ws, size_t ws_size, hipStream_t stream) {
  if (ws_size < WS_END) { fprintf(stderr, "kernel_launch: workspace too small (%zu < %zu)\n", ws_size, (size_t)WS_END); return; }
  mk_launch(d_in, d_out, d_ws, stream);
}
```

Measured before the change: 3.223 ms.

## Restructure megakernel: S5 scans as GEMMs, retention state pass, bf16 residual, single launch

Recasts the S5 state-space scan as blocked matrix products run on the tiled GEMM engine, using new epilogues, a custom schedule and strided A operands. Splits retention into a state-accumulation pass and an output pass. Keeps the residual stream in bf16 instead of fp32, prefetches conv weights into LDS inside the up-projection epilogue, and raises the attention skip threshold. Switches the default to one persistent launch with grid barriers instead of one launch per phase. This removes launch overhead and serial scan cost, at the price of bf16 residual precision loss, a changed attention threshold and a large block of new code.

```diff
diff --git a/kernel.hip b/kernel.hip
--- a/kernel.hip
+++ b/kernel.hip
@@ -34,25 +34,27 @@
 }
 
 constexpr size_t MiB = 1u << 20;
-constexpr size_t WS_CTL = 0, CTL_BYTES = 1 * MiB;
+constexpr size_t WS_CTL = 0, CTL_BYTES = 32768;
 constexpr size_t WS_MODS = 1 * MiB;
 constexpr size_t WS_R64C = 2 * MiB, WS_R64S = WS_R64C + 2048 * 32 * 4, WS_R128C = WS_R64S + 2048 * 32 * 4, WS_R128S = WS_R128C + 2048 * 64 * 4;
-constexpr size_t WS_S5LAM = 3 * MiB + 512 * 1024, WS_S5BB = WS_S5LAM + 2 * 32 * 64 * 2 * 4, WS_S5CC = WS_S5BB + 2 * 32 * 128 * 16 * 2;
+constexpr size_t WS_S5LAM = 3 * MiB + 512 * 1024;
 constexpr size_t WS_PS = 5 * MiB;
 constexpr size_t WS_EDGE = 11 * MiB, EDGE_ARR = (size_t)NBLK128 * 2 * FFH * 4;
+constexpr size_t WS_S5PB = WS_EDGE, WS_S5MR = WS_S5PB + (size_t)32 * 256 * 256 * 2;
+static_assert(WS_S5MR + (size_t)32 * 256 * 512 * 2 <= WS_EDGE + 3 * EDGE_ARR, "s5 matrices");
 constexpr size_t WS_W = 31 * MiB;
 constexpr size_t W_INAB = WS_W, W_OUTAB = W_INAB + 1280 * 1024 * 2, W_GLU = W_OUTAB + 1024 * 1024 * 2, W_UQ = W_GLU + 512 * 512 * 2, W_UKV = W_UQ + 768 * 384 * 2,
                  W_INCD = W_UKV + 1024 * 256 * 2, W_OUTCD = W_INCD + 3072 * 1024 * 2, W_UP = W_OUTCD + 1024 * 1024 * 2, W_DN = W_UP + 2 * (size_t)5632 * 1024 * 2, W_END = W_DN + 2 * (size_t)1024 * 2816 * 2;
 static_assert(W_END <= 79 * MiB, "weights");
-constexpr size_t WS_HC = 79 * MiB;
-constexpr size_t WS_XN = 95 * MiB;
-constexpr size_t WS_R = 167 * MiB;
-constexpr size_t R_U = WS_R, R_CQ = R_U + (size_t)TT * 512 * 2, R_CKV = R_CQ + (size_t)TT * 384 * 2, R_CAT = WS_R;
-constexpr size_t R_Q = WS_R + 81 * MiB, R_K = R_Q + (size_t)TT * 768 * 2, R_V = R_K + (size_t)TT * 768 * 2, R_G = R_V + (size_t)TT * 512 * 2, R_END0 = R_G + (size_t)TT * 512 * 2;
+constexpr size_t WS_HB = 79 * MiB;
+constexpr size_t WS_XN = 151 * MiB;
+constexpr size_t WS_R = 223 * MiB;
+constexpr size_t R_A5 = WS_R, R_CQ = R_A5 + (size_t)32 * 2304 * 512 * 2, R_CKV = R_CQ + (size_t)TT * 384 * 2, R_CAT = WS_R;
+constexpr size_t R_Q = WS_R + 117 * MiB, R_K = R_Q + (size_t)TT * 768 * 2, R_V = R_K + (size_t)TT * 768 * 2, R_G = R_CQ, R_END0 = R_V + (size_t)TT * 512 * 2;
 constexpr size_t R_HH = WS_R;
-constexpr size_t R_CAT1 = WS_R, R_RK = R_CAT1 + (size_t)TT * 1024 * 2, R_RV = R_RK + (size_t)TT * 512 * 2, R_RG = R_RV + (size_t)TT * 512 * 2, R_GK = R_RG + (size_t)TT * 512 * 2, R_GV = R_GK + (size_t)TT * 256 * 2;
+constexpr size_t R_CAT1 = WS_R, R_RK = R_CAT1 + (size_t)TT * 1024 * 2, R_RV = R_RK + (size_t)TT * 512 * 2, R_RG = R_RV + (size_t)TT * 512 * 2, R_GK = R_RG + (size_t)TT * 512 * 2, R_GV = R_GK + (size_t)TT * 256 * 2, R_ST = R_GV + (size_t)TT * 256 * 2;
 constexpr size_t WS_END = WS_R + 261 * MiB;
-static_assert(R_CKV + (size_t)TT * 256 * 2 <= R_Q && R_END0 <= WS_END && R_HH + (size_t)TT * FFH * 2 <= WS_END && R_GV + (size_t)TT * 256 * 2 <= WS_END && WS_END <= 512 * MiB, "ws map");
+static_assert(R_G + (size_t)TT * 512 * 2 <= R_Q && R_CKV + (size_t)TT * 256 * 2 <= R_Q && R_END0 <= WS_END && R_HH + (size_t)TT * FFH * 2 <= WS_END && R_ST + (size_t)16 * 4 * 2 * 8 * 16384 * 2 <= WS_END && WS_END <= 512 * MiB, "ws map");
 
 namespace pg8 {
 constexpr int BM = 256, BK = 64, HALF = 128, HTB = HALF * BK * 2, STAGE_BYTES = 8 * HTB, NXCD = 8, WGM = 8;
@@ -60,7 +62,7 @@
 __host__ __device__ __forceinline__ void stage_rc(int b, int& R, int& C) { const int st = b / 1024, sb = b % 1024, swz = sb ^ (((sb >> 9) & 1) << 5); R = (st >> 1) * 16 + swz / 64; C = (st & 1) * 32 + (swz % 64) / 2; }
 __host__ __device__ __forceinline__ int perm32(int rho) { const int n = rho >> 4, i = rho & 15; return 8 * (i >> 2) + 4 * n + (i & 3); }
 struct Unit { int pm, pn; };
-struct Gemm { const bf16_t* A; const bf16_t* Bt; int K; };
+struct Gemm { const bf16_t* A; const bf16_t* Bt; int K; int lda; };
 struct StaticOrder {
     int nM, nN, nwg, G, c;
     __host__ __device__ void init(int nM_, int nN_, int G_, int c_) { nM = nM_; nN = nN_; nwg = nM * nN; G = G_; c = c_; }
@@ -74,15 +76,15 @@
 template <class Epi, class Sched, bool APERM>
 __device__ __forceinline__ void gemm_phase(LAS unsigned char* lds, const Gemm g, const Sched& S, const Epi& E) {
     const int tid = threadIdx.x, wid = __builtin_amdgcn_readfirstlane(tid >> 6), lane = tid & 63, wr = wid >> 2, wc = wid & 3, fr = lane & 15, fq = lane >> 4;
-    const int K = g.K, nt = K / BK;
+    const int K = g.K, nt = K / BK, lda = g.lda;
     unsigned voffA[2], voffB[2];
 #pragma unroll
     for (int i = 0; i < 2; ++i) { int R, C; stage_rc(tid * 16 + i * 8192, R, C); const int Rb = (R & ~31) + perm32(R & 31);
         const int Ra = APERM ? (128 * (R >> 6) + 8 * (R & 15) + ((R >> 4) & 3)) : R;
-        voffA[i] = (unsigned)(Ra * K + C) * 2u; voffB[i] = (unsigned)(Rb * K + C) * 2u; }
+        voffA[i] = (unsigned)(Ra * lda + C) * 2u; voffB[i] = (unsigned)(Rb * K + C) * 2u; }
     const size_t kstep = (size_t)(BK * 2);
-    const size_t hstepB = (size_t)HALF * K * 2, hstepA = APERM ? (size_t)4 * K * 2 : hstepB;
-    const size_t tstep = (size_t)256 * K * 2;
+    const size_t hstepB = (size_t)HALF * K * 2, hstepA = APERM ? (size_t)4 * lda * 2 : (size_t)HALF * lda * 2;
+    const size_t tstep = (size_t)256 * K * 2, tstepA = (size_t)256 * lda * 2;
     const unsigned ldsw = (unsigned)wid * 1024u;
     const int aoff = lds_byte(wr * 64 + fr, fq * 8), boff = lds_byte(wc * 32 + fr, fq * 8);
 #define PG8_SA(b, h) (((b) * 2 + (h)) * HTB)
@@ -109,7 +111,8 @@
 #pragma unroll
                 for (int n = 0; n < 2; ++n) acc[a][b][m][n] = (f32x4){0.f, 0.f, 0.f, 0.f};
     bf16x8 At[4][2], B0[2][2], B1[2][2];
-    const char* cA = (const char*)g.A + (size_t)cur.pm * tstep; const char* cB = (const char*)g.Bt + (size_t)cur.pn * tstep;
+    const char* cA = (const char*)g.A + (size_t)cur.pm * tstepA; const char* cB = (const char*)g.Bt + (size_t)cur.pn * tstep;
+    if constexpr (Epi::PREFETCH) E.prefetch(cur, 0);
     PG8_STAGE(PG8_SB(0, 0), cB, voffB); PG8_STAGE(PG8_SB(0, 1), cB + hstepB, voffB); PG8_STAGE(PG8_SA(0, 0), cA, voffA); PG8_STAGE(PG8_SA(0, 1), cA + hstepA, voffA);
     if (wr == 1) PG8_BAR;
     PG8_WAIT_V(2); PG8_BAR;
@@ -117,7 +120,7 @@
     PG8_WAIT_V(6); PG8_BAR;
     for (;;) {
         const bool has_next = S.next(ui + 1, nxt);
-        const char* nA = has_next ? (const char*)g.A + (size_t)nxt.pm * tstep : cA; const char* nB = has_next ? (const char*)g.Bt + (size_t)nxt.pn * tstep : cB;
+        const char* nA = has_next ? (const char*)g.A + (size_t)nxt.pm * tstepA : cA; const char* nB = has_next ? (const char*)g.Bt + (size_t)nxt.pn * tstep : cB;
         for (int t = 0; t < nt; t += 2) {
             const bool last = (t == nt - 2);
             const char* a1 = cA + (size_t)(t + 1) * kstep;
@@ -133,7 +136,8 @@
             PG8_WAIT_V(8); PG8_WAIT_L(0); PG8_BAR; PG8_MMA(1, 0, At, B0); PG8_MMA(1, 1, At, B1); PG8_BAR; PG8_SCHED;
         }
         if (wr == 0) PG8_BAR;
-        E(acc, cur, wr, wc, fr, fq);
+        if constexpr (Epi::PREFETCH) { if (has_next) E.prefetch(nxt, (ui + 1) & 1); }
+        E(acc, cur, wr, wc, fr, fq, ui & 1);
         if (!has_next) break;
 #pragma unroll
         for (int a = 0; a < 2; ++a)
@@ -177,21 +181,28 @@
     }
 };
 
-enum { EK_INAB = 0, EK_Q, EK_KV, EK_GLU, EK_RES, EK_UP, EK_INCD };
+enum { EK_INAB = 0, EK_Q, EK_KV, EK_GLU, EK_RES, EK_UP, EK_INCD, EK_S5E, EK_S5Y };
+struct SchedS5 { int G, c; __device__ __forceinline__ bool next(int i, pg8::Unit& u) const { const int L = i * G + c; if (L >= 288) return false; u.pm = L; u.pn = L / 9; return true; } };
 template <bool UPK> struct Epi {
+    static constexpr bool PREFETCH = UPK;
     int kind;
     unsigned char* ws;
     LAS float* scr;
-    const float* hin_c; const float* hin_l; float* hout_c; float* hout_l; const float* gate;
+    const float* hin_c; const float* hin_l; const float* gate;
     const float* cw; const float* cb;
     const float* bglu;
     const float* gq; const float* gk;
 
-    __device__ __forceinline__ void operator()(const f32x4 (&acc)[2][2][4][2], const pg8::Unit& u, int wr, int wc, int fr, int fq) const {
+    __device__ __forceinline__ void prefetch(const pg8::Unit& u, int buf) const {
+        const int t = threadIdx.x, arr = t >> 7, col = t & 127; const float* src = (arr < 3 ? cw + arr * FFH : cb) + u.pn * 128 + col;
+        const int wv = __builtin_amdgcn_readfirstlane(t >> 6);
+        __builtin_amdgcn_global_load_lds((const unsigned*)src, (LAS unsigned*)(scr + buf * 512 + wv * 64), 4, 0, 0);
+    }
+    __device__ __forceinline__ void operator()(const f32x4 (&acc)[2][2][4][2], const pg8::Unit& u, int wr, int wc, int fr, int fq, int buf) const {
         const int jt = u.pm % 9, bb = u.pm / 9; const bool lat = jt != 0;
         const int rloc0 = wr * 64 + fr;
         if (!UPK && kind == EK_INAB) {
-            bf16_t* U = (bf16_t*)(ws + R_U); bf16_t* CQ = (bf16_t*)(ws + R_CQ); bf16_t* CKV = (bf16_t*)(ws + R_CKV); bf16_t* Kb = (bf16_t*)(ws + R_K);
+            bf16_t* A5 = (bf16_t*)(ws + R_A5); bf16_t* CQ = (bf16_t*)(ws + R_CQ); bf16_t* CKV = (bf16_t*)(ws + R_CKV); bf16_t* Kb = (bf16_t*)(ws + R_K);
             float* PS = (float*)(ws + WS_PS); const float* cs = (const float*)(ws + WS_R64C); const float* sn = (const float*)(ws + WS_R64S);
 #pragma unroll
             for (int bj = 0; bj < 2; ++bj) {
@@ -204,7 +215,7 @@
                     for (int m = 0; m < 4; ++m) {
                         const int rl = ai * 128 + m * 16 + rloc0; const size_t row = (size_t)u.pm * 256 + rl;
                         f32x4 v0 = acc[ai][bj][m][0], v1 = acc[ai][bj][m][1];
-                        if (cbase < 512) store8(U + row * 512 + c0, v0, v1);
+                        if (cbase < 512) { const int pos = jt * 256 + rl; store8(A5 + ((size_t)(c0 >> 4) * 2304 + bb * 144 + (pos >> 4)) * 512 + (pos & 15) * 16 + (c0 & 15), v0, v1); }
                         else if (cbase < 1152) {
                             float s = (v0[0] * v0[0] + v0[1] * v0[1]) + (v0[2] * v0[2] + v0[3] * v0[3]) + (v1[0] * v1[0] + v1[1] * v1[1]) + (v1[2] * v1[2] + v1[3] * v1[3]);
                             s += __shfl_xor(s, 16); s += __shfl_xor(s, 32);
@@ -278,7 +289,7 @@
             }
         } else if (!UPK && kind == EK_RES) {
             const float* hi_ = lat ? hin_l + ((size_t)bb * NLAT + (jt - 1) * 256) * DMODEL : hin_c + (size_t)bb * NCTX * DMODEL;
-            float* ho_ = lat ? hout_l + ((size_t)bb * NLAT + (jt - 1) * 256) * DMODEL : hout_c + (size_t)bb * NCTX * DMODEL;
+            bf16_t* HB = (bf16_t*)(ws + WS_HB) + (size_t)u.pm * 256 * DMODEL; const bool first = hin_l != nullptr;
             const float* gt = gate + (size_t)(lat ? bb : 16) * 6144;
 #pragma unroll
             for (int bj = 0; bj < 2; ++bj) {
@@ -286,16 +297,17 @@
 #pragma unroll
                 for (int ai = 0; ai < 2; ++ai)
 #pragma unroll
-                    for (int m = 0; m < 4; ++m) { const size_t off = (size_t)(ai * 128 + m * 16 + rloc0) * DMODEL + c0;
-                        const f32x4 h0 = *(const f32x4*)(hi_ + off), h1 = *(const f32x4*)(hi_ + off + 4);
-                        *(f32x4*)(ho_ + off) = h0 + g0 * acc[ai][bj][m][0]; *(f32x4*)(ho_ + off + 4) = h1 + g1 * acc[ai][bj][m][1]; }
+                    for (int m = 0; m < 4; ++m) { const size_t off = (size_t)(ai * 128 + m * 16 + rloc0) * DMODEL + c0; f32x4 h0, h1;
+                        if (first) { h0 = *(const f32x4*)(hi_ + off); h1 = *(const f32x4*)(hi_ + off + 4); }
+                        else { const u32x4 hw = *(const u32x4*)(HB + off); h0 = (f32x4){bflo(hw.x), bfhi(hw.x), bflo(hw.y), bfhi(hw.y)}; h1 = (f32x4){bflo(hw.z), bfhi(hw.z), bflo(hw.w), bfhi(hw.w)}; }
+                        store8(HB + off, h0 + g0 * acc[ai][bj][m][0], h1 + g1 * acc[ai][bj][m][1]); }
             }
         } else if (UPK) {
             bf16_t* HH = (bf16_t*)(ws + R_HH); float* EP = (float*)(ws + WS_EDGE); float* EG = EP + EDGE_ARR / 4; float* EA = EG + EDGE_ARR / 4;
             const int jc = u.pn * 128 + wc * 32 + 8 * fq;
-            float w0[8], w1[8], w2[8], cbv[8], pvv[8], nxx[8];
-#pragma unroll
-            for (int c = 0; c < 8; ++c) { w0[c] = cw[jc + c]; w1[c] = cw[FFH + jc + c]; w2[c] = cw[2 * FFH + jc + c]; cbv[c] = cb[jc + c];
+            float w0[8], w1[8], w2[8], cbv[8], pvv[8], nxx[8]; const LAS float* cl = scr + buf * 512 + wc * 32 + 8 * fq;
+#pragma unroll
+            for (int c = 0; c < 8; ++c) { w0[c] = cl[c]; w1[c] = cl[128 + c]; w2[c] = cl[256 + c]; cbv[c] = cl[384 + c];
                 const float pv_ = __shfl_up(acc[1][0][3][c >> 2][c & 3], 1, 16), nx_ = __shfl_down(acc[0][0][0][c >> 2][c & 3], 1, 16);
                 pvv[c] = fr == 0 ? 0.f : pv_; nxx[c] = fr == 15 ? 0.f : nx_; }
             const size_t tok0 = (size_t)u.pm * 256 + wr * 128 + 8 * fr; const int blk = 2 * u.pm + wr;
@@ -320,6 +332,27 @@
                         for (int c = 0; c < 4; ++c) { o0[c] = gelu_t(hv[c]) * gv[c]; o1[c] = gelu_t(hv[4 + c]) * gv[4 + c]; }
                         store8(HH + (tok0 + idx) * FFH + jc, o0, o1); }
                 }
+        } else if (!UPK && kind == EK_S5E) {
+            float* E = (float*)(ws + WS_XN);
+#pragma unroll
+            for (int bj = 0; bj < 2; ++bj)
+#pragma unroll
+                for (int ai = 0; ai < 2; ++ai)
+#pragma unroll
+                    for (int m = 0; m < 4; ++m) { float* d = E + ((size_t)u.pm * 256 + ai * 128 + m * 16 + rloc0) * 256 + bj * 128 + wc * 32 + 8 * fq;
+                        *(f32x4*)d = acc[ai][bj][m][0]; *(f32x4*)(d + 4) = acc[ai][bj][m][1]; }
+        } else if (!UPK && kind == EK_S5Y) {
+            bf16_t* G = (bf16_t*)(ws + R_G); const int g = u.pn, j9 = u.pm - 9 * g;
+#pragma unroll
+            for (int bj = 0; bj < 2; ++bj) { const int n0 = bj * 128 + wc * 32 + 8 * fq, t = n0 >> 4, h0 = n0 & 15;
+#pragma unroll
+                for (int ai = 0; ai < 2; ++ai)
+#pragma unroll
+                    for (int m = 0; m < 4; ++m) { const int cr = j9 * 256 + ai * 128 + m * 16 + rloc0, b = cr / 144, c = cr - b * 144;
+                        f32x4 v0 = acc[ai][bj][m][0], v1 = acc[ai][bj][m][1];
+#pragma unroll
+                        for (int q = 0; q < 4; ++q) { v0[q] = gelu_t(v0[q]); v1[q] = gelu_t(v1[q]); }
+                        store8(G + ((size_t)b * RB + 16 * c + t) * 512 + 16 * g + h0, v0, v1); } }
         } else if (!UPK && kind == EK_INCD) {
             const int pn = u.pn; const int grp = pn < 2 ? 0 : pn < 4 ? 1 : pn < 6 ? 2 : pn < 8 ? 3 : pn < 10 ? 4 : pn == 10 ? 5 : 6;
             const bool roped = (grp == 0 || grp == 1 || grp == 4 || grp == 5), hnorm = (grp == 4 || grp == 5);
@@ -384,7 +417,7 @@
 };
 namespace att {
 constexpr int NW = 8, QBLK = 32, KVBLK = 64;
-constexpr float THR = 0.f;
+constexpr float THR = 8.f;
 #define SBAR() __builtin_amdgcn_sched_barrier(0)
 __device__ __forceinline__ int crow(int r, int hi) { return (r & 3) + 8 * (r >> 2) + 4 * hi; }
 __device__ __forceinline__ int v_st(int k, int c) { const int kk = (k & ~0xC) | ((k & 4) << 1) | ((k & 8) >> 1); return ((kk >> 3) * 4 + (c >> 5)) * 512 + ((kk & 7) * 32 + (c & 31)) * 2; }
@@ -592,63 +625,135 @@
 #undef PART
 #undef FIN
 }
+
+__device__ __forceinline__ void ret_state_unit(const bf16_t* __restrict__ Kh, const bf16_t* __restrict__ Vh, bf16_t* ST  , int dir, int hf  , float l2, char* lds) {
+  int tid_ = threadIdx.x; asm volatile("" : "+v"(tid_));
+  const int tid = tid_, wid = tid >> 6, lane = tid & 63, r32 = lane & 31, hi = lane >> 5, d0k = wid & 3, dvp = wid >> 2;
+  constexpr int SHV = KVBLK * 128 * 2; char* K_lds = lds; char* V_lds = lds + 2 * SHV;
+  const int sr = tid >> 4, sc = (tid & 15) * 8, vst0 = v_st(sr, sc), vst1 = v_st(32 + sr, sc);
+  const float w0 = dir ? __builtin_amdgcn_exp2f(l2 * (float)sr) : __builtin_amdgcn_exp2f(l2 * (float)(63 - sr)), w1 = dir ? __builtin_amdgcn_exp2f(l2 * (float)(32 + sr)) : __builtin_amdgcn_exp2f(l2 * (float)(31 - sr));
+  const float dec64 = __builtin_amdgcn_exp2f(64.f * l2);
+  const int kb = (int)(uintptr_t)K_lds + v_rd_base(lane) + d0k * 512, vb = (int)(uintptr_t)V_lds + v_rd_base(lane) + (2 * hf + dvp) * 512;
+  f32x16 o0 = {};
+  bf16x8 ks0, ks1, vs0, vs1;
+#define RS_TILE(s) (dir ? ((s) < 4 ? 3 - (s) : 39 - (s)) : (s))
+#define RS_LOAD(s) do { const long k0 = 64L * RS_TILE(s); ks0 = *reinterpret_cast<const bf16x8*>(&Kh[(k0 + sr) * 512 + sc]); ks1 = *reinterpret_cast<const bf16x8*>(&Kh[(k0 + 32 + sr) * 512 + sc]); \
+    vs0 = *reinterpret_cast<const bf16x8*>(&Vh[(k0 + sr) * 512 + sc]); vs1 = *reinterpret_cast<const bf16x8*>(&Vh[(k0 + 32 + sr) * 512 + sc]); } while (0)
+#define RS_SCALE(VV, SCL) do { const u32x4 u_ = __builtin_bit_cast(u32x4, VV); u32x4 r_; r_[0] = pk2(bflo(u_[0]) * (SCL), bfhi(u_[0]) * (SCL)); r_[1] = pk2(bflo(u_[1]) * (SCL), bfhi(u_[1]) * (SCL)); \
+    r_[2] = pk2(bflo(u_[2]) * (SCL), bfhi(u_[2]) * (SCL)); r_[3] = pk2(bflo(u_[3]) * (SCL), bfhi(u_[3]) * (SCL)); VV = __builtin_bit_cast(bf16x8, r_); } while (0)
+#define RS_WRITE(b) do { *(bf16x8*)(K_lds + (b) * SHV + vst0) = ks0; *(bf16x8*)(K_lds + (b) * SHV + vst1) = ks1; RS_SCALE(vs0, w0); RS_SCALE(vs1, w1); \
+    *(bf16x8*)(V_lds + (b) * SHV + vst0) = vs0; *(bf16x8*)(V_lds + (b) * SHV + vst1) = vs1; } while (0)
+  RS_LOAD(0); asm volatile("s_waitcnt vmcnt(0)" ::: "memory"); RS_WRITE(0); __syncthreads();
+#pragma unroll 1
+  for (int s = 0; s < 36; ++s) {
+    const int bsel = s & 1;
+    if (s + 1 < 36) RS_LOAD(s + 1);
+    if (s >= 4 && ((s - 4) & 3) == 0) {
+      const int uq = dir ? 7 - ((s - 4) >> 2) : ((s - 4) >> 2); bf16_t* dst = ST + (size_t)uq * 16384 + (size_t)(32 * d0k) * 128 + 32 * (2 * hf + dvp) + r32;
+#pragma unroll
+      for (int r = 0; r < 16; ++r) { const int row = crow(r, hi); dst[row * 128] = f2bf(o0[r]); }
+    }
+#pragma unroll
+    for (int r = 0; r < 16; ++r) o0[r] *= dec64;
+    const int kbb = kb + bsel * SHV, vbb = vb + bsel * SHV;
+#define RS_STEP(KS) do { const s16x4 al = tr_read<(KS) * 4096>(kbb), ah = tr_read<(KS) * 4096 + 2048>(kbb); \
+      const s16x4 b0l = tr_read<(KS) * 4096>(vbb), b0h = tr_read<(KS) * 4096 + 2048>(vbb); \
+      asm volatile("s_waitcnt lgkmcnt(0)" ::: "memory"); SBAR(); \
+      const bf16x8 af = (bf16x8){al[0], al[1], al[2], al[3], ah[0], ah[1], ah[2], ah[3]}; \
+      o0 = __builtin_amdgcn_mfma_f32_32x32x16_bf16(af, (bf16x8){b0l[0], b0l[1], b0l[2], b0l[3], b0h[0], b0h[1], b0h[2], b0h[3]}, o0, 0, 0, 0); } while (0)
+    RS_STEP(0); RS_STEP(1); RS_STEP(2); RS_STEP(3);
+#undef RS_STEP
+    if (s + 1 < 36) { asm volatile("s_waitcnt vmcnt(0)" ::: "memory"); RS_WRITE(bsel ^ 1); }
+    __syncthreads();
+  }
+#undef RS_TILE
+#undef RS_LOAD
+#undef RS_SCALE
+#undef RS_WRITE
+}
+
+__device__ __forceinline__ void ret_out_unit(bf16_t* Qb  , const bf16_t* __restrict__ Kh, const bf16_t* __restrict__ Vh, const bf16_t* __restrict__ Sf, const bf16_t* __restrict__ Sb,
+                                             const bf16_t* Gb, float lf2, float lb2, char* lds) {
+  using SH = Shm<128>;
+  int tid_ = threadIdx.x; asm volatile("" : "+v"(tid_));
+  const int tid = tid_, wid = tid >> 6, lane = tid & 63, r32 = lane & 31, hi = lane >> 5;
+  char* V_lds = lds; char* K_lds = lds + 2 * SH::V;
+  f32x16 o[4] = {}; bf16x8 qr[8];
+  const bf16_t* Qw = Qb + (long)(wid * QBLK + r32) * 1024 + hi * 8;
+#pragma unroll
+  for (int d0 = 0; d0 < 8; ++d0) qr[d0] = *reinterpret_cast<const bf16x8*>(Qw + d0 * 16);
+  const int sr = tid >> 4, sc = (tid & 15) * 8, vst0 = v_st(sr, sc), vst1 = v_st(32 + sr, sc);
+  const int vb0 = (int)(uintptr_t)V_lds + v_rd_base(lane);
+  const float nrel = (float)(wid * QBLK + r32), nlane = nrel - 4.f * (float)hi;
+  const float ff = __builtin_amdgcn_exp2f(lf2 * (nrel + 1.f)), fb = __builtin_amdgcn_exp2f(lb2 * (256.f - nrel));
+  bf16x8 vs0, vs1, ks0, ks1;
+#define KSWZ(row, colB) ((row) * 256 + ((colB) ^ (((row) & 7) << 4)))
+#define RO_LOAD(j) do { if ((j) < 4) { const long k0 = 64L * (j); vs0 = *reinterpret_cast<const bf16x8*>(&Vh[(k0 + sr) * 512 + sc]); vs1 = *reinterpret_cast<const bf16x8*>(&Vh[(k0 + 32 + sr) * 512 + sc]); \
+      ks0 = *reinterpret_cast<const bf16x8*>(&Kh[(k0 + sr) * 512 + sc]); ks1 = *reinterpret_cast<const bf16x8*>(&Kh[(k0 + 32 + sr) * 512 + sc]); } \
+    else { const bf16_t* S_ = ((j) < 6 ? Sf : Sb) + (size_t)(((j) & 1) * 64) * 128; vs0 = *reinterpret_cast<const bf16x8*>(&S_[sr * 128 + sc]); vs1 = *reinterpret_cast<const bf16x8*>(&S_[(32 + sr) * 128 + sc]); } } while (0)
+#define RO_WRITE(b, j) do { *(bf16x8*)(V_lds + (b) * SH::V + vst0) = vs0; *(bf16x8*)(V_lds + (b) * SH::V + vst1) = vs1; \
+    if ((j) < 4) { *(bf16x8*)(K_lds + (b) * SH::K + KSWZ(sr, sc * 2)) = ks0; *(bf16x8*)(K_lds + (b) * SH::K + KSWZ(32 + sr, sc * 2)) = ks1; } } while (0)
+#define RO_SCALE(QQ, SCL) ({ const u32x4 u_ = __builtin_bit_cast(u32x4, QQ); u32x4 r_; r_[0] = pk2(bflo(u_[0]) * (SCL), bfhi(u_[0]) * (SCL)); r_[1] = pk2(bflo(u_[1]) * (SCL), bfhi(u_[1]) * (SCL)); \
+    r_[2] = pk2(bflo(u_[2]) * (SCL), bfhi(u_[2]) * (SCL)); r_[3] = pk2(bflo(u_[3]) * (SCL), bfhi(u_[3]) * (SCL)); __builtin_bit_cast(bf16x8, r_); })
+  RO_LOAD(0); asm volatile("s_waitcnt vmcnt(0)" ::: "memory"); RO_WRITE(0, 0); __syncthreads();
+#pragma unroll 1
+  for (int j = 0; j < 8; ++j) {
+    const int bsel = j & 1; bf16x8 pa0, pa1, pa2, pa3;
+    if (j + 1 < 8) RO_LOAD(j + 1);
+    if (j < 4) {
+      f32x16 p0 = {}, p1 = {}; const char* Kbuf = K_lds + bsel * SH::K;
+#pragma unroll
+      for (int d0 = 0; d0 < 8; ++d0) { const int cb = (d0 * 16 + hi * 8) * 2;
+        const bf16x8 b0 = *reinterpret_cast<const bf16x8*>(Kbuf + KSWZ(r32, cb)); const bf16x8 b1 = *reinterpret_cast<const bf16x8*>(Kbuf + KSWZ(32 + r32, cb));
+        p0 = __builtin_amdgcn_mfma_f32_32x32x16_bf16(b0, qr[d0], p0, 0, 0, 0); p1 = __builtin_amdgcn_mfma_f32_32x32x16_bf16(b1, qr[d0], p1, 0, 0, 0); }
+      ret_weights(p0, p1, 2, nlane - (float)(64 * j), lf2, lb2);
+      pack_p(p0, p1, pa0, pa1, pa2, pa3);
+    } else {
+      const float w = j < 6 ? ff : fb; const bool od = (j & 1) != 0;
+      if (od) { pa0 = RO_SCALE(qr[4], w); pa1 = RO_SCALE(qr[5], w); pa2 = RO_SCALE(qr[6], w); pa3 = RO_SCALE(qr[7], w); }
+      else { pa0 = RO_SCALE(qr[0], w); pa1 = RO_SCALE(qr[1], w); pa2 = RO_SCALE(qr[2], w); pa3 = RO_SCALE(qr[3], w); }
+    }
+    SBAR();
+    pv_d0(o, vb0 + bsel * SH::V, pa0, pa1, pa2, pa3);
+    if (j + 1 < 8) { asm volatile("s_waitcnt vmcnt(0)" ::: "memory"); RO_WRITE(bsel ^ 1, j + 1); }
+    __syncthreads();
+  }
+  bf16_t* Ow = Qb + (long)(wid * QBLK) * 1024; const bf16_t* Gw = Gb + (long)(wid * QBLK) * 512;
+#pragma unroll
+  for (int r = 0; r < 16; ++r) {
+    float ss = (o[0][r] * o[0][r] + o[1][r] * o[1][r]) + (o[2][r] * o[2][r] + o[3][r] * o[3][r]);
+#pragma unroll
+    for (int off = 1; off < 32; off <<= 1) ss += __shfl_xor(ss, off);
+    const float rs = rsqrtf(ss * (1.f / 128.f) + EPS_N); const int orow = crow(r, hi);
+#pragma unroll
+    for (int d0 = 0; d0 < 4; ++d0) { const float g = bf1(Gw[(long)orow * 512 + d0 * 32 + r32]); Ow[(long)orow * 1024 + d0 * 32 + r32] = f2bf(o[d0][r] * rs * silu_t(g)); }
+    SBAR();
+  }
+  __syncthreads();
+#undef KSWZ
+#undef RO_LOAD
+#undef RO_WRITE
+#undef RO_SCALE
+}
 #undef SBAR
 }
 constexpr int NWAVES = 8;
 constexpr int RING_BYTES = 131072, SCR_OFF = RING_BYTES, MISC_OFF = SCR_OFF + 8192, LDS_BYTES = 147456;
 
-__device__ __forceinline__ void s5_wave(unsigned char* ws, const float* dskip_all, int g, int b, LAS unsigned char* lw, int lane) {
-  const bf16_t* U = (const bf16_t*)(ws + R_U); bf16_t* G = (bf16_t*)(ws + R_G); float* YP = (float*)(ws + WS_XN);
-  const float* LAM = (const float*)(ws + WS_S5LAM); const bf16_t* BB = (const bf16_t*)(ws + WS_S5BB); const bf16_t* CC = (const bf16_t*)(ws + WS_S5CC);
-  const int col = lane & 31, hi = lane >> 5, h16 = lane & 15, q4 = lane >> 4;
-  bf16x8 bbf[4], bbb[4], ccf[2][4];
-#pragma unroll
-  for (int j = 0; j < 4; ++j) { bbf[j] = *(const bf16x8*)(BB + ((size_t)(0 * 32 + g) * 128 + 32 * j + col) * 16 + 8 * hi); bbb[j] = *(const bf16x8*)(BB + ((size_t)(1 * 32 + g) * 128 + 32 * j + col) * 16 + 8 * hi); }
-#pragma unroll
-  for (int c = 0; c < 2; ++c)
-#pragma unroll
-    for (int ks = 0; ks < 4; ++ks) ccf[c][ks] = *(const bf16x8*)(CC + ((size_t)(c * 32 + g) * 16 + h16) * 128 + 32 * ks + 8 * q4);
-  const float l0r = LAM[((hi * 32 + g) * 64 + col) * 2], l0i = LAM[((hi * 32 + g) * 64 + col) * 2 + 1], l1r = LAM[((hi * 32 + g) * 64 + 32 + col) * 2], l1i = LAM[((hi * 32 + g) * 64 + 32 + col) * 2 + 1];
-  const float dsk = dskip_all[g * 16 + h16];
-  float s0r = 0.f, s0i = 0.f, s1r = 0.f, s1i = 0.f;
-  const int rho = lane & 31, chain_r = (rho >> 2) & 1, tok_r = (rho & 3) + 4 * (rho >> 3);
-  const size_t rowb = (size_t)b * RB;
-#define S5_POS(chain, sig) ((chain) ? ((sig) < 256 ? 255 - (sig) : 2559 - (sig)) : (sig))
-  bf16x8 ua; { const int pos = S5_POS(chain_r, tok_r); ua = *(const bf16x8*)(U + (rowb + pos) * 512 + 16 * g + 8 * hi); }
-  for (int s = 0; s < 144; ++s) {
-    const bf16x8 zero = {0, 0, 0, 0, 0, 0, 0, 0};
-    const bf16x8 a1 = chain_r ? zero : ua, a2 = chain_r ? ua : zero;
-    if (s + 1 < 144) { const int pos = S5_POS(chain_r, 16 * (s + 1) + tok_r); ua = *(const bf16x8*)(U + (rowb + pos) * 512 + 16 * g + 8 * hi); }
-    f32x16 acc[4];
-#pragma unroll
-    for (int j = 0; j < 4; ++j) { acc[j] = __builtin_amdgcn_mfma_f32_32x32x16_bf16(a1, bbf[j], f32x16{}, 0, 0, 0); acc[j] = __builtin_amdgcn_mfma_f32_32x32x16_bf16(a2, bbb[j], acc[j], 0, 0, 0); }
-    LAS unsigned char* lc = lw + hi * (16 * 272);
-#pragma unroll
-    for (int r = 0; r < 16; ++r) {
-      const float n0r = l0r * s0r - l0i * s0i + acc[0][r], n0i = l0r * s0i + l0i * s0r + acc[1][r]; s0r = n0r; s0i = n0i;
-      const float n1r = l1r * s1r - l1i * s1i + acc[2][r], n1i = l1r * s1i + l1i * s1r + acc[3][r]; s1r = n1r; s1i = n1i;
-      *(LAS unsigned*)(lc + r * 272 + col * 4) = pk2(s0r, s0i); *(LAS unsigned*)(lc + r * 272 + 128 + col * 4) = pk2(s1r, s1i);
-    }
-    asm volatile("s_waitcnt lgkmcnt(0)" ::: "memory");
-    f32x4 y[2];
-#pragma unroll
-    for (int c = 0; c < 2; ++c) { y[c] = (f32x4){0.f, 0.f, 0.f, 0.f};
-#pragma unroll
-      for (int ks = 0; ks < 4; ++ks) { const bf16x8 af = *(const LAS bf16x8*)(lw + c * (16 * 272) + h16 * 272 + (32 * ks + 8 * q4) * 2);
-        y[c] = __builtin_amdgcn_mfma_f32_16x16x32_bf16(af, ccf[c][ks], y[c], 0, 0, 0); } }
-    const bool second = (s >= 8 && s < 16) || s >= 80;
-    if (second) asm volatile("s_waitcnt vmcnt(0)" ::: "memory");
-#pragma unroll
-    for (int c = 0; c < 2; ++c)
-#pragma unroll
-      for (int rg = 0; rg < 4; ++rg) { const int sig = 16 * s + 4 * q4 + rg, pos = S5_POS(c, sig);
-        float* yp = YP + (((size_t)b * 32 + g) * RB + pos) * 16 + h16;
-        if (!second) *yp = y[c][rg];
-        else { const float other = __hip_atomic_load(yp, __ATOMIC_RELAXED, __HIP_MEMORY_SCOPE_AGENT); const size_t gi = (rowb + pos) * 512 + 16 * g + h16;
-          const float tot = y[c][rg] + other + dsk * bf1(U[gi]); G[gi] = f2bf(gelu_t(tot)); } }
-    asm volatile("s_waitcnt lgkmcnt(0)" ::: "memory");
-  }
-#undef S5_POS
+__device__ __forceinline__ void s5_chunk_scan(unsigned char* ws, int g, int b, int dir, int p) {
+  const float* E = (const float*)(ws + WS_XN) + ((size_t)g * 2304 + (size_t)b * 144) * 256 + dir * 128 + 2 * p;
+  bf16_t* A5 = (bf16_t*)(ws + R_A5) + ((size_t)g * 2304 + (size_t)b * 144) * 512 + 256 + dir * 128 + 2 * p;
+  const float* LAM = (const float*)(ws + WS_S5LAM) + ((size_t)(dir * 32 + g) * 64 + p) * 2; const float lr = LAM[0], li = LAM[1];
+  float sr = 0.f, si = 0.f;
+#define S5_CH(sig) (dir ? ((sig) < 16 ? 15 - (sig) : 159 - (sig)) : (sig))
+#pragma unroll 1
+  for (int s0 = 0; s0 < 144; s0 += 16) { f32x2 e[16];
+#pragma unroll
+    for (int q = 0; q < 16; ++q) e[q] = *(const f32x2*)(E + (size_t)S5_CH(s0 + q) * 256);
+#pragma unroll
+    for (int q = 0; q < 16; ++q) { *(unsigned*)(A5 + (size_t)S5_CH(s0 + q) * 512) = pk2(sr, si);
+      const float nr = lr * sr - li * si + e[q][0], ni = lr * si + li * sr + e[q][1]; sr = nr; si = ni; } }
+#undef S5_CH
 }
 
 #define XB_TMO      128
@@ -719,8 +824,12 @@
 __device__ __forceinline__ void wt_item(const float* W, int K, int Nsrc, int Ndst, bf16_t* WT, int map, const float* kscale, LAS float* scr, int item, int lane) {
   const int nblk = Ndst / 32, kb = item / nblk, nb = item % nblk, k0 = 64 * kb, n0 = 32 * nb;
   const int src = wt_src(map, n0 + (lane & 31), Nsrc);
-#pragma unroll 8
-  for (int i = 0; i < 32; ++i) { const int kk = 2 * i + (lane >> 5); float v = src >= 0 ? W[(size_t)(k0 + kk) * Nsrc + src] : 0.f; if (kscale) v *= kscale[k0 + kk]; scr[kk * 33 + (lane & 31)] = v; }
+  float wv[32];
+  const float* Wp = W + (size_t)(k0 + (lane >> 5)) * Nsrc + (src >= 0 ? src : 0);
+#pragma unroll
+  for (int i = 0; i < 32; ++i) wv[i] = Wp[(size_t)(2 * i) * Nsrc];
+#pragma unroll
+  for (int i = 0; i < 32; ++i) { const int kk = 2 * i + (lane >> 5); float v = src >= 0 ? wv[i] : 0.f; if (kscale) v *= kscale[k0 + kk]; scr[kk * 33 + (lane & 31)] = v; }
   asm volatile("s_waitcnt lgkmcnt(0)" ::: "memory");
   const int c = lane & 7;
 #pragma unroll
@@ -731,10 +840,43 @@
 }
 __device__ __forceinline__ const float* hrow_ptr(const float* hc, const float* hl, int row) { const int b = row / RB, pos = row - b * RB; return pos < NCTX ? hc + ((size_t)b * NCTX + pos) * DMODEL : hl + ((size_t)b * NLAT + pos - NCTX) * DMODEL; }
 
+__device__ __forceinline__ void fixup_tile(unsigned char* ws, const float* cw, int pm, int l, int tid) {
+  bf16_t* HH = (bf16_t*)(ws + R_HH); const float* EP = (const float*)(ws + WS_EDGE); const float* EG = EP + EDGE_ARR / 4; const float* EA = EG + EDGE_ARR / 4;
+#pragma unroll 11
+  for (int it = 0; it < 22; ++it) { const int idx = tid + it * (NWAVES * 64); const int e4 = idx / FFH, j = idx - e4 * FFH, blk = 2 * pm + (e4 >> 1), e = e4 & 1, bi = blk % 18; const size_t i = ((size_t)blk * 2 + e) * FFH + j;
+    if (l == 1 && bi < 2) continue;
+    float cv = EP[i];
+    if (e == 0) { if (!(bi == 0 || bi == 2)) cv += cw[j] * EA[((size_t)(blk - 1) * 2 + 1) * FFH + j]; }
+    else { if (!(bi == 1 || bi == 17)) cv += cw[2 * FFH + j] * EA[((size_t)(blk + 1) * 2 + 0) * FFH + j]; }
+    HH[((size_t)blk * 128 + (e ? 127 : 0)) * FFH + j] = f2bf(gelu_t(cv) * EG[i]); }
+}
+__device__ __forceinline__ void norm_rows(unsigned char* ws, const float* x, const float* ctx, bool first, int l, int which, int sel, int w0, int wstride, int lane) {
+  const float* MODS = (const float*)(ws + WS_MODS); const bf16_t* HB = (const bf16_t*)(ws + WS_HB); bf16_t* XN = (bf16_t*)(ws + WS_XN);
+  const int nrows = sel == 0 ? TT : sel == 1 ? 16 * NLAT : 16 * NCTX;
+  for (int i = w0; i < nrows; i += wstride) {
+    int b, pos; if (sel == 0) { b = i / RB; pos = i - b * RB; } else if (sel == 1) { b = i >> 11; pos = NCTX + (i & 2047); } else { b = i >> 8; pos = i & 255; }
+    const int row = b * RB + pos;
+    const float* md = MODS + ((size_t)l * 17 + (pos < NCTX ? 16 : b)) * 6144 + which * 3 * 1024;
+    f32x4 v[4]; float ss = 0.f;
+    if (first) { const float* hr = hrow_ptr(ctx, x, row);
+#pragma unroll
+      for (int j = 0; j < 4; ++j) v[j] = *(const f32x4*)(hr + lane * 4 + 256 * j); }
+    else { const bf16_t* hr = HB + (size_t)row * 1024;
+#pragma unroll
+      for (int j = 0; j < 4; ++j) { const u32x2 w = *(const u32x2*)(hr + lane * 4 + 256 * j); v[j] = (f32x4){bflo(w.x), bfhi(w.x), bflo(w.y), bfhi(w.y)}; } }
+#pragma unroll
+    for (int j = 0; j < 4; ++j) ss += (v[j][0] * v[j][0] + v[j][1] * v[j][1]) + (v[j][2] * v[j][2] + v[j][3] * v[j][3]);
+    const float rs = rsqrtf(wave_sum64(ss) * (1.f / 1024.f) + EPS_N);
+#pragma unroll
+    for (int j = 0; j < 4; ++j) { const f32x4 sh = *(const f32x4*)(md + lane * 4 + 256 * j), sc = *(const f32x4*)(md + 1024 + lane * 4 + 256 * j);
+      const f32x4 o = v[j] * rs * (sc + 1.f) + sh; u32x2 w; w.x = pk2(o[0], o[1]); w.y = pk2(o[2], o[3]); *(u32x2*)(XN + (size_t)row * 1024 + lane * 4 + 256 * j) = w; }
+  }
+}
+struct SchedCtx { int c; __device__ __forceinline__ bool next(int i, pg8::Unit& u) const { if (i > 0) return false; u.pm = 9 * (c >> 2); u.pn = c & 3; return true; } };
 template <int ph> __device__ __forceinline__ void run_phase(const MArgs& a, unsigned char* lds, int tid, int lane, int wave, int G, int bx, int vcu) {
   LAS unsigned char* L = (LAS unsigned char*)lds; unsigned char* ws = a.ws;
   const float* x = a.in[0]; const float* ctx = a.in[2];
-  float* MODS = (float*)(ws + WS_MODS); float* HC = (float*)(ws + WS_HC); float* HL = a.out;
+  float* MODS = (float*)(ws + WS_MODS); const bf16_t* HB = (const bf16_t*)(ws + WS_HB);
   const int gw = vcu * NWAVES + wave, NGW = G * NWAVES;
   if (ph == 0) {
     if (bx < 192) {
@@ -745,9 +887,13 @@
       float acc[17];
 #pragma unroll
       for (int r = 0; r < 17; ++r) acc[r] = 0.f;
-      for (int k = wave * 128; k < wave * 128 + 128; ++k) { const float wv = W[(size_t)k * 6144];
-#pragma unroll
-        for (int r = 0; r < 17; ++r) acc[r] += cond[r * 1024 + k] * wv; }
+      for (int k0 = wave * 128; k0 < wave * 128 + 128; k0 += 16) { float wv[16];
+#pragma unroll
+        for (int q = 0; q < 16; ++q) wv[q] = W[(size_t)(k0 + q) * 6144];
+#pragma unroll
+        for (int q = 0; q < 16; ++q)
+#pragma unroll
+          for (int r = 0; r < 17; ++r) acc[r] += cond[r * 1024 + k0 + q] * wv[q]; }
 #pragma unroll
       for (int r = 0; r < 17; ++r) red[(wave * 17 + r) * 64 + lane] = acc[r];
       __syncthreads();
@@ -755,6 +901,38 @@
 #pragma unroll
         for (int w = 0; w < 8; ++w) s += red[(w * 17 + r) * 64 + c];
         MODS[((size_t)l * 17 + r) * 6144 + cc * 64 + c] = s; }
+      __syncthreads();
+    }
+    else if (bx < 224) {
+      const int g = bx - 192;
+      LAS float* POW = (LAS float*)L; LAS float* BBc = POW + 2 * 17 * 64 * 2; LAS float* CCc = BBc + 2 * 64 * 16 * 2; LAS float* KT = CCc + 2 * 16 * 64 * 2;
+      if (tid < 128) { const int d = tid >> 6, p = tid & 63, i = (d * 32 + g) * 64 + p;
+        const float lr = a.in[8][i], li = a.in[9][i], dt = expf(a.in[10][d * 32 + g]); const float ar = lr * dt, ai = li * dt;
+        for (int k = 0; k <= 16; ++k) { const float mag = expf(ar * (float)k); float sv, cv; sincosf(ai * (float)k, &sv, &cv); POW[((d * 17 + k) * 64 + p) * 2] = mag * cv; POW[((d * 17 + k) * 64 + p) * 2 + 1] = mag * sv; }
+        const float er = POW[((d * 17 + 1) * 64 + p) * 2], ei = POW[((d * 17 + 1) * 64 + p) * 2 + 1];
+        const float den = lr * lr + li * li, cr = ((er - 1.f) * lr + ei * li) / den, ci = (ei * lr - (er - 1.f) * li) / den;
+        for (int h = 0; h < 16; ++h) { const float br = a.in[11][(size_t)i * 16 + h], bi = a.in[12][(size_t)i * 16 + h];
+          BBc[((d * 64 + p) * 16 + h) * 2] = cr * br - ci * bi; BBc[((d * 64 + p) * 16 + h) * 2 + 1] = cr * bi + ci * br;
+          CCc[((d * 16 + h) * 64 + p) * 2] = a.in[13][((size_t)(d * 32 + g) * 16 + h) * 64 + p]; CCc[((d * 16 + h) * 64 + p) * 2 + 1] = a.in[14][((size_t)(d * 32 + g) * 16 + h) * 64 + p]; }
+        float* LAM = (float*)(ws + WS_S5LAM); LAM[(size_t)i * 2] = POW[((d * 17 + 16) * 64 + p) * 2]; LAM[(size_t)i * 2 + 1] = POW[((d * 17 + 16) * 64 + p) * 2 + 1]; }
+      __syncthreads();
+      for (int e = tid; e < 2 * 16 * 256; e += NWAVES * 64) { const int d = e >> 12, k = (e >> 8) & 15, hp = (e >> 4) & 15, h = e & 15; float s = 0.f;
+        for (int p = 0; p < 64; ++p) { const float cr = CCc[((d * 16 + hp) * 64 + p) * 2], ci = CCc[((d * 16 + hp) * 64 + p) * 2 + 1], pr = POW[((d * 17 + k) * 64 + p) * 2], pi = POW[((d * 17 + k) * 64 + p) * 2 + 1];
+          const float xr = cr * pr - ci * pi, xi = cr * pi + ci * pr; s += xr * BBc[((d * 64 + p) * 16 + h) * 2] - xi * BBc[((d * 64 + p) * 16 + h) * 2 + 1]; }
+        KT[e] = s; }
+      __syncthreads();
+      bf16_t* PB = (bf16_t*)(ws + WS_S5PB) + (size_t)g * 256 * 256;
+      for (int e = tid; e < 256 * 256; e += NWAVES * 64) { const int n = e >> 8, col = e & 255, d = n >> 7, nn = n & 127, p = nn >> 1, ri = nn & 1, tau = col >> 4, h = col & 15, kp = d ? tau : 15 - tau;
+        const float pr = POW[((d * 17 + kp) * 64 + p) * 2], pi = POW[((d * 17 + kp) * 64 + p) * 2 + 1], br = BBc[((d * 64 + p) * 16 + h) * 2], bi = BBc[((d * 64 + p) * 16 + h) * 2 + 1];
+        PB[e] = f2bf(ri ? pr * bi + pi * br : pr * br - pi * bi); }
+      bf16_t* MR = (bf16_t*)(ws + WS_S5MR) + (size_t)g * 256 * 512;
+      for (int e = tid; e < 256 * 512; e += NWAVES * 64) { const int r = e >> 9, k = e & 511, t = r >> 4, hp = r & 15; float v;
+        if (k < 256) { const int tau = k >> 4, h = k & 15; v = 0.f; if (tau <= t) v += KT[((0 * 16 + (t - tau)) * 16 + hp) * 16 + h]; if (tau >= t) v += KT[((1 * 16 + (tau - t)) * 16 + hp) * 16 + h];
+          if (tau == t && h == hp) v += a.in[15][g * 16 + h]; }
+        else { const int kk = k - 256, d = kk >> 7, nn = kk & 127, p = nn >> 1, ri = nn & 1, kp = d ? 16 - t : t + 1;
+          const float pr = POW[((d * 17 + kp) * 64 + p) * 2], pi = POW[((d * 17 + kp) * 64 + p) * 2 + 1], cr = CCc[((d * 16 + hp) * 64 + p) * 2], ci = CCc[((d * 16 + hp) * 64 + p) * 2 + 1];
+          v = ri ? -(cr * pi + ci * pr) : (cr * pr - ci * pi); }
+        MR[e] = f2bf(v); }
       __syncthreads();
     }
     {
@@ -767,12 +945,8 @@
       WT_MAT(a.in[16], 512, 512, 512, W_GLU, 0, (const float*)nullptr);
       WT_MAT(a.in[19], 384, 768, 768, W_UQ, 0, a.in[18]);
       WT_MAT(a.in[21], 256, 1024, 1024, W_UKV, 0, a.in[20]);
-      WT_MAT(a.in[22], 1024, 3072, 3072, W_INCD, 1, (const float*)nullptr);
-      WT_MAT(a.in[23], 1024, 1024, 1024, W_OUTCD, 0, (const float*)nullptr);
       WT_MAT(a.in[27], 1024, 5632, 5632, W_UP, 2, (const float*)nullptr);
-      WT_MAT(a.in[27] + (size_t)1024 * 5632, 1024, 5632, 5632, W_UP + (size_t)5632 * 1024 * 2, 2, (const float*)nullptr);
       WT_MAT(a.in[30], 2816, 1024, 1024, W_DN, 0, (const float*)nullptr);
-      WT_MAT(a.in[30] + (size_t)2816 * 1024, 2816, 1024, 1024, W_DN + (size_t)1024 * 2816 * 2, 0, (const float*)nullptr);
 #undef WT_MAT
     }
     { const int gt = vcu * 512 + tid, NT_ = G * 512;
@@ -781,61 +955,65 @@
         float sv, cv; sincosf(pos * inv, &sv, &cv); c64[i] = cv; s64[i] = sv; }
       for (int i = gt; i < 2048 * 64; i += NT_) { const int t = i >> 6, j = i & 63, ii = j & 31; const float inv = powf(10000.f, -(float)ii / 32.f), pos = j < 32 ? (float)(t >> 6) : (float)(t & 63);
         float sv, cv; sincosf(pos * inv, &sv, &cv); c128[i] = cv; s128[i] = sv; }
-      float* LAM = (float*)(ws + WS_S5LAM); bf16_t* BB = (bf16_t*)(ws + WS_S5BB); bf16_t* CC = (bf16_t*)(ws + WS_S5CC);
-      for (int i = gt; i < 4096; i += NT_) { const int dg = i >> 6, p = i & 63;
-        const float lr = a.in[8][i], li = a.in[9][i], dt = expf(a.in[10][dg]);
-        const float ar = lr * dt, ai = li * dt, mag = expf(ar); float sv, cv; sincosf(ai, &sv, &cv); const float er = mag * cv, ei = mag * sv;
-        const float den = lr * lr + li * li, cr = ((er - 1.f) * lr + ei * li) / den, ci = (ei * lr - (er - 1.f) * li) / den;
-        LAM[i * 2] = er; LAM[i * 2 + 1] = ei;
-        const int jr = 2 * (p >> 5), colp = p & 31;
-        for (int h = 0; h < 16; ++h) { const float br = a.in[11][(size_t)i * 16 + h], bi = a.in[12][(size_t)i * 16 + h];
-          BB[((size_t)dg * 128 + 32 * jr + colp) * 16 + h] = f2bf(cr * br - ci * bi); BB[((size_t)dg * 128 + 32 * (jr + 1) + colp) * 16 + h] = f2bf(cr * bi + ci * br);
-          CC[((size_t)dg * 16 + h) * 128 + 2 * p] = f2bf(a.in[13][((size_t)dg * 16 + h) * 64 + p]); CC[((size_t)dg * 16 + h) * 128 + 2 * p + 1] = f2bf(-a.in[14][((size_t)dg * 16 + h) * 64 + p]); }
+    }
+  } else if (ph == 1) {
+    norm_rows(ws, x, ctx, true, 0, 0, 0, gw, NGW, lane);
+  } else if (ph == 16) {
+    norm_rows(ws, x, ctx, false, 1, 1, 1, gw, NGW, lane);
+  } else if (ph == 24 || ph == 26) {
+    norm_rows(ws, x, ctx, false, ph == 24 ? 0 : 1, ph == 24 ? 1 : 0, 2, gw, NGW, lane);
+  } else if (ph == 23 || ph == 25) {
+    if (bx < 64) {
+      Epi<false> E{}; E.ws = ws; E.scr = (LAS float*)(L + SCR_OFF); E.kind = EK_RES; E.gate = MODS + (ph == 23 ? 2 : 5) * 1024; E.hin_c = ph == 23 ? ctx : nullptr; E.hin_l = ph == 23 ? x : nullptr;
+      SchedCtx S; S.c = bx;
+      if (ph == 23) { pg8::Gemm g{(const bf16_t*)(ws + R_CAT), (const bf16_t*)(ws + W_OUTAB), 1024, 1024}; pg8::gemm_phase<Epi<false>, SchedCtx, false>(L, g, S, E); }
+      else { pg8::Gemm g{(const bf16_t*)(ws + R_HH), (const bf16_t*)(ws + W_DN), 2816, 2816}; pg8::gemm_phase<Epi<false>, SchedCtx, false>(L, g, S, E); }
+    } else {
+      const int gw2 = (bx - 64) * NWAVES + wave, NGW2 = (G - 64) * NWAVES;
+      norm_rows(ws, x, ctx, false, ph == 23 ? 0 : 1, ph == 23 ? 1 : 0, 1, gw2, NGW2, lane);
+      if (ph == 25) {
+        LAS float* scr = (LAS float*)(L + wave * 16384); int base = 0;
+#define WT_MAT(Wp, K_, Nsrc_, Ndst_, dst_, map_, ks_) do { const int ni = ((K_) / 64) * ((Ndst_) / 32); int it0 = gw2 - (base % NGW2); if (it0 < 0) it0 += NGW2; \
+          for (int it = it0; it < ni; it += NGW2) wt_item((Wp), (K_), (Nsrc_), (Ndst_), (bf16_t*)(ws + (dst_)), (map_), (ks_), scr, it, lane); base += ni; } while (0)
+        WT_MAT(a.in[22], 1024, 3072, 3072, W_INCD, 1, (const float*)nullptr);
+        WT_MAT(a.in[23], 1024, 1024, 1024, W_OUTCD, 0, (const float*)nullptr);
+        WT_MAT(a.in[27] + (size_t)1024 * 5632, 1024, 5632, 5632, W_UP + (size_t)5632 * 1024 * 2, 2, (const float*)nullptr);
+        WT_MAT(a.in[30] + (size_t)2816 * 1024, 2816, 1024, 1024, W_DN + (size_t)1024 * 2816 * 2, 0, (const float*)nullptr);
+#undef WT_MAT
       }
     }
-  } else if (ph == 1 || ph == 6 || ph == 10 || ph == 14) {
-    const int l = ph >= 10 ? 1 : 0, which = (ph == 6 || ph == 14) ? 1 : 0; const bool latonly = ph == 14;
-    const float* hc = ph == 1 ? ctx : HC; const float* hl = ph == 1 ? x : HL; bf16_t* XN = (bf16_t*)(ws + WS_XN);
-    for (int row = gw; row < TT; row += NGW) {
-      const int b = row / RB, pos = row - b * RB; if (latonly && pos < NCTX) continue;
-      const float* hr = hrow_ptr(hc, hl, row); const float* md = MODS + ((size_t)l * 17 + (pos < NCTX ? 16 : b)) * 6144 + which * 3 * 1024;
-      f32x4 v[4]; float ss = 0.f;
-#pragma unroll
-      for (int j = 0; j < 4; ++j) { v[j] = *(const f32x4*)(hr + lane * 4 + 256 * j); ss += (v[j][0] * v[j][0] + v[j][1] * v[j][1]) + (v[j][2] * v[j][2] + v[j][3] * v[j][3]); }
-      const float rs = rsqrtf(wave_sum64(ss) * (1.f / 1024.f) + EPS_N);
-#pragma unroll
-      for (int j = 0; j < 4; ++j) { const f32x4 sh = *(const f32x4*)(md + lane * 4 + 256 * j), sc = *(const f32x4*)(md + 1024 + lane * 4 + 256 * j);
-        const f32x4 o = v[j] * rs * (sc + 1.f) + sh; u32x2 w; w.x = pk2(o[0], o[1]); w.y = pk2(o[2], o[3]); *(u32x2*)(XN + (size_t)row * 1024 + lane * 4 + 256 * j) = w; }
-    }
-  } else if (ph == 2 || ph == 5 || ph == 7 || ph == 9 || ph == 11 || ph == 13 || ph == 15 || ph == 17) {
-    const int l = ph >= 10 ? 1 : 0;
-    if (ph == 7 || ph == 15) {
+  } else if (ph == 2 || ph == 7 || ph == 9 || ph == 11 || ph == 13 || ph == 15 || ph == 17 || ph == 19) {
+    const int l = ph >= 12 ? 1 : 0;
+    if (ph == 9 || ph == 17) {
       Epi<true> E{}; E.kind = EK_UP; E.ws = ws; E.scr = (LAS float*)(L + SCR_OFF); E.cw = a.in[28] + (size_t)l * 3 * FFH; E.cb = a.in[29] + (size_t)l * FFH;
-      pg8::Gemm g{(const bf16_t*)(ws + WS_XN), (const bf16_t*)(ws + W_UP + (size_t)l * 5632 * 1024 * 2), 1024};
-      if (ph == 7) { SchedFull S; S.so.init(144, 22, G, bx); pg8::gemm_phase<Epi<true>, SchedFull, true>(L, g, S, E); }
+      pg8::Gemm g{(const bf16_t*)(ws + WS_XN), (const bf16_t*)(ws + W_UP + (size_t)l * 5632 * 1024 * 2), 1024, 1024};
+      if (ph == 9) { SchedFull S; S.so.init(144, 22, G, bx); pg8::gemm_phase<Epi<true>, SchedFull, true>(L, g, S, E); }
       else { SchedLat S; S.so.init(128, 22, G, bx); pg8::gemm_phase<Epi<true>, SchedLat, true>(L, g, S, E); }
     } else {
       Epi<false> E{}; E.ws = ws; E.scr = (LAS float*)(L + SCR_OFF);
-      if (ph == 2) { E.kind = EK_INAB; pg8::Gemm g{(const bf16_t*)(ws + WS_XN), (const bf16_t*)(ws + W_INAB), 1024}; SchedFull S; S.so.init(144, 5, G, bx); pg8::gemm_phase<Epi<false>, SchedFull, false>(L, g, S, E); }
-      else if (ph == 11) { E.kind = EK_INCD; E.gq = a.in[25]; E.gk = a.in[26]; pg8::Gemm g{(const bf16_t*)(ws + WS_XN), (const bf16_t*)(ws + W_INCD), 1024};
+      if (ph == 2) { E.kind = EK_INAB; pg8::Gemm g{(const bf16_t*)(ws + WS_XN), (const bf16_t*)(ws + W_INAB), 1024, 1024}; SchedFull S; S.so.init(144, 5, G, bx); pg8::gemm_phase<Epi<false>, SchedFull, false>(L, g, S, E); }
+      else if (ph == 13) { E.kind = EK_INCD; E.gq = a.in[25]; E.gk = a.in[26]; pg8::Gemm g{(const bf16_t*)(ws + WS_XN), (const bf16_t*)(ws + W_INCD), 1024, 1024};
         SchedInCd S; S.so.init(128, 12, G, bx); S.G = G; S.c = bx; pg8::gemm_phase<Epi<false>, SchedInCd, false>(L, g, S, E); }
       else {
-        E.kind = EK_RES; const int which = (ph == 9 || ph == 17) ? 1 : 0; E.gate = MODS + (size_t)l * 17 * 6144 + (which * 3 + 2) * 1024;
-        E.hin_c = ph == 5 ? ctx : HC; E.hin_l = ph == 5 ? x : HL; E.hout_c = HC; E.hout_l = HL;
-        if (ph == 5) { pg8::Gemm g{(const bf16_t*)(ws + R_CAT), (const bf16_t*)(ws + W_OUTAB), 1024}; SchedFull S; S.so.init(144, 4, G, bx); pg8::gemm_phase<Epi<false>, SchedFull, false>(L, g, S, E); }
-        else if (ph == 9) { pg8::Gemm g{(const bf16_t*)(ws + R_HH), (const bf16_t*)(ws + W_DN), 2816}; SchedFull S; S.so.init(144, 4, G, bx); pg8::gemm_phase<Epi<false>, SchedFull, false>(L, g, S, E); }
-        else if (ph == 13) { pg8::Gemm g{(const bf16_t*)(ws + R_CAT1), (const bf16_t*)(ws + W_OUTCD), 1024}; SchedLat S; S.so.init(128, 4, G, bx); pg8::gemm_phase<Epi<false>, SchedLat, false>(L, g, S, E); }
-        else { pg8::Gemm g{(const bf16_t*)(ws + R_HH), (const bf16_t*)(ws + W_DN + (size_t)1024 * 2816 * 2), 2816}; SchedLat S; S.so.init(128, 4, G, bx); pg8::gemm_phase<Epi<false>, SchedLat, false>(L, g, S, E); }
+        E.kind = EK_RES; const int which = (ph == 11 || ph == 19) ? 1 : 0; E.gate = MODS + (size_t)l * 17 * 6144 + (which * 3 + 2) * 1024;
+        E.hin_c = ph == 7 ? ctx : nullptr; E.hin_l = ph == 7 ? x : nullptr;
+        if (ph == 7) { pg8::Gemm g{(const bf16_t*)(ws + R_CAT), (const bf16_t*)(ws + W_OUTAB), 1024, 1024}; SchedLat S; S.so.init(128, 4, G, bx); pg8::gemm_phase<Epi<false>, SchedLat, false>(L, g, S, E); }
+        else if (ph == 11) { pg8::Gemm g{(const bf16_t*)(ws + R_HH), (const bf16_t*)(ws + W_DN), 2816, 2816}; SchedLat S; S.so.init(128, 4, G, bx); pg8::gemm_phase<Epi<false>, SchedLat, false>(L, g, S, E); }
+        else if (ph == 15) { pg8::Gemm g{(const bf16_t*)(ws + R_CAT1), (const bf16_t*)(ws + W_OUTCD), 1024, 1024}; SchedLat S; S.so.init(128, 4, G, bx); pg8::gemm_phase<Epi<false>, SchedLat, false>(L, g, S, E); }
+        else { pg8::Gemm g{(const bf16_t*)(ws + R_HH), (const bf16_t*)(ws + W_DN + (size_t)1024 * 2816 * 2), 2816, 2816}; SchedLat S; S.so.init(128, 4, G, bx); pg8::gemm_phase<Epi<false>, SchedLat, false>(L, g, S, E); }
       }
     }
   } else if (ph == 3) {
-    if (bx < 64) { const int id = bx * 8 + wave; s5_wave(ws, a.in[15], id & 31, id >> 5, L + wave * 8704, lane); }
-    else {
-      Epi<false> E{}; E.ws = ws; E.scr = (LAS float*)(L + SCR_OFF);
-      { E.kind = EK_Q; pg8::Gemm g{(const bf16_t*)(ws + R_CQ), (const bf16_t*)(ws + W_UQ), 384}; SchedFull S; S.so.init(144, 3, G - 64, bx - 64); pg8::gemm_phase<Epi<false>, SchedFull, false>(L, g, S, E); }
-      { E.kind = EK_KV; pg8::Gemm g{(const bf16_t*)(ws + R_CKV), (const bf16_t*)(ws + W_UKV), 256}; SchedFull S; S.so.init(144, 4, G - 64, bx - 64); pg8::gemm_phase<Epi<false>, SchedFull, false>(L, g, S, E); }
-    }
+    Epi<false> E{}; E.ws = ws; E.scr = (LAS float*)(L + SCR_OFF);
+    { E.kind = EK_S5E; pg8::Gemm g{(const bf16_t*)(ws + R_A5), (const bf16_t*)(ws + WS_S5PB), 256, 512}; SchedS5 S; S.G = G; S.c = bx; pg8::gemm_phase<Epi<false>, SchedS5, false>(L, g, S, E); }
+    { E.kind = EK_Q; pg8::Gemm g{(const bf16_t*)(ws + R_CQ), (const bf16_t*)(ws + W_UQ), 384, 384}; SchedFull S; S.so.init(144, 3, G, bx); pg8::gemm_phase<Epi<false>, SchedFull, false>(L, g, S, E); }
+    { E.kind = EK_KV; pg8::Gemm g{(const bf16_t*)(ws + R_CKV), (const bf16_t*)(ws + W_UKV), 256, 256}; SchedFull S; S.so.init(144, 4, G, bx); pg8::gemm_phase<Epi<false>, SchedFull, false>(L, g, S, E); }
   } else if (ph == 4) {
+    for (int w = gw; w < 1024; w += NGW) s5_chunk_scan(ws, w & 31, (w >> 5) & 15, w >> 9, lane);
+  } else if (ph == 5) {
+    Epi<false> E{}; E.ws = ws; E.scr = (LAS float*)(L + SCR_OFF); E.kind = EK_S5Y;
+    pg8::Gemm g{(const bf16_t*)(ws + R_A5), (const bf16_t*)(ws + WS_S5MR), 512, 512}; SchedS5 S; S.G = G; S.c = bx; pg8::gemm_phase<Epi<false>, SchedS5, false>(L, g, S, E);
+  } else if (ph == 6) {
     const bf16_t* Q = (const bf16_t*)(ws + R_Q); const bf16_t* Kb = (const bf16_t*)(ws + R_K); const bf16_t* Vb = (const bf16_t*)(ws + R_V); bf16_t* CAT = (bf16_t*)(ws + R_CAT);
 #pragma unroll 1
     for (int k = 0; k < 2; ++k) { const int u = vcu + 256 * k, bh = u >> 3, qb = u & 7, b = bh >> 2, h = bh & 3; const size_t r0 = (size_t)b * RB + NCTX + 256 * qb;
@@ -843,9 +1021,9 @@
     if (vcu >= 64 && vcu < 128) { const int bh = vcu - 64, b = bh >> 2, h = bh & 3; const size_t r0 = (size_t)b * RB;
       att::attn_unit<192, 0, 0, 768, 768, 512, 1024, 0>(Q + r0 * 768 + 192 * h, Kb + r0 * 768 + 192 * h, Vb + r0 * 512 + 128 * h, CAT + r0 * 1024 + 512 + 128 * h, NCTX, (char*)lds, 0, 0.f, 0.f, nullptr); }
     Epi<false> E{}; E.ws = ws; E.scr = (LAS float*)(L + SCR_OFF); E.kind = EK_GLU; E.bglu = a.in[17];
-    pg8::Gemm g{(const bf16_t*)(ws + R_G), (const bf16_t*)(ws + W_GLU), 512}; SchedFull S; S.so.init(144, 2, G, bx); pg8::gemm_phase<Epi<false>, SchedFull, false>(L, g, S, E);
-  } else if (ph == 8 || ph == 16) {
-    const int l = ph == 16 ? 1 : 0; const float* cw = a.in[28] + (size_t)l * 3 * FFH; bf16_t* HH = (bf16_t*)(ws + R_HH);
+    pg8::Gemm g{(const bf16_t*)(ws + R_G), (const bf16_t*)(ws + W_GLU), 512, 512}; SchedFull S; S.so.init(144, 2, G, bx); pg8::gemm_phase<Epi<false>, SchedFull, false>(L, g, S, E);
+  } else if (ph == 10 || ph == 18) {
+    const int l = ph == 18 ? 1 : 0; const float* cw = a.in[28] + (size_t)l * 3 * FFH; bf16_t* HH = (bf16_t*)(ws + R_HH);
     const float* EP = (const float*)(ws + WS_EDGE); const float* EG = EP + EDGE_ARR / 4; const float* EA = EG + EDGE_ARR / 4;
     for (int i = vcu * 512 + tid; i < NBLK128 * 2 * FFH; i += G * 512) { const int j = i % FFH, be = i / FFH, e = be & 1, blk = be >> 1, bi = blk % 18;
       if (l == 1 && bi < 2) continue;
@@ -853,25 +1031,30 @@
       if (e == 0) { if (!(bi == 0 || bi == 2)) cv += cw[j] * EA[((size_t)(blk - 1) * 2 + 1) * FFH + j]; }
       else { if (!(bi == 1 || bi == 17)) cv += cw[2 * FFH + j] * EA[((size_t)(blk + 1) * 2 + 0) * FFH + j]; }
       HH[((size_t)blk * 128 + (e ? 127 : 0)) * FFH + j] = f2bf(gelu_t(cv) * EG[i]); }
-  } else if (ph == 12) {
+  } else if (ph == 14) {
     bf16_t* CAT1 = (bf16_t*)(ws + R_CAT1); const bf16_t* RK = (const bf16_t*)(ws + R_RK); const bf16_t* RV = (const bf16_t*)(ws + R_RV); const bf16_t* RG = (const bf16_t*)(ws + R_RG);
     const bf16_t* GK = (const bf16_t*)(ws + R_GK); const bf16_t* GV = (const bf16_t*)(ws + R_GV);
+    { const int bh = vcu >> 2, dir = (vcu >> 1) & 1, hf = vcu & 1, b = bh >> 2, h = bh & 3; const float dl = a.in[24][dir * 4 + h];
+      const float l2 = __uint_as_float(__builtin_amdgcn_readfirstlane(__float_as_uint(-log1pf(expf(-dl)) * LOG2E)));
+      att::ret_state_unit(RK + (size_t)b * RB * 512 + 128 * h, RV + (size_t)b * RB * 512 + 128 * h, (bf16_t*)(ws + R_ST) + (size_t)(bh * 2 + dir) * 8 * 16384, dir, hf, l2, (char*)lds); }
 #pragma unroll 1
     for (int k = 0; k < 2; ++k) { const int u = vcu + 256 * k, bh = u >> 3, qb = u & 7, b = bh >> 2, h = bh & 3; const size_t r0 = (size_t)b * RB + NCTX + 256 * qb, rb = (size_t)b * RB;
       att::attn_unit<128, 0, 1, 1024, 256, 256, 1024, 0>(CAT1 + r0 * 1024 + 512 + 128 * h, GK + rb * 256 + 128 * (h >> 1), GV + rb * 256 + 128 * (h >> 1), CAT1 + r0 * 1024 + 512 + 128 * h, RB, (char*)lds, 0, 0.f, 0.f, nullptr); }
+  } else if (ph == 22) {
+    bf16_t* CAT1 = (bf16_t*)(ws + R_CAT1); const bf16_t* RK = (const bf16_t*)(ws + R_RK); const bf16_t* RV = (const bf16_t*)(ws + R_RV); const bf16_t* RG = (const bf16_t*)(ws + R_RG); const bf16_t* ST = (const bf16_t*)(ws + R_ST);
 #pragma unroll 1
-    for (int k = 0; k < 2; ++k) { const int u = vcu + 256 * k, bh = u >> 3, qb = u & 7, b = bh >> 2, h = bh & 3; const size_t r0 = (size_t)b * RB + NCTX + 256 * qb, rb = (size_t)b * RB;
+    for (int k = 0; k < 2; ++k) { const int u = vcu + 256 * k, bh = u >> 3, qb = u & 7, b = bh >> 2, h = bh & 3; const size_t r0 = (size_t)b * RB + NCTX + 256 * qb;
       const float dl_f = a.in[24][h], dl_b = a.in[24][4 + h]; const float lf2 = __uint_as_float(__builtin_amdgcn_readfirstlane(__float_as_uint(-log1pf(expf(-dl_f)) * LOG2E))), lb2 = __uint_as_float(__builtin_amdgcn_readfirstlane(__float_as_uint(-log1pf(expf(-dl_b)) * LOG2E)));
-      att::attn_unit<128, 1, 0, 1024, 512, 512, 1024, 512>(CAT1 + r0 * 1024 + 128 * h, RK + rb * 512 + 128 * h, RV + rb * 512 + 128 * h, CAT1 + r0 * 1024 + 128 * h, RB, (char*)lds, 256 * qb, lf2, lb2, RG + r0 * 512 + 128 * h); }
-  } else if (ph == 18) {
+      att::ret_out_unit(CAT1 + r0 * 1024 + 128 * h, RK + r0 * 512 + 128 * h, RV + r0 * 512 + 128 * h, ST + ((size_t)(bh * 2 + 0) * 8 + qb) * 16384, ST + ((size_t)(bh * 2 + 1) * 8 + qb) * 16384, RG + r0 * 512 + 128 * h, lf2, lb2, (char*)lds); }
+  } else if (ph == 20) {
     const float* gf = a.in[31];
-    for (int row = gw; row < 16 * NLAT; row += NGW) { float* hr = HL + (size_t)row * 1024;
+    for (int row = gw; row < 16 * NLAT; row += NGW) { const bf16_t* hr = HB + ((size_t)(row >> 11) * RB + NCTX + (row & 2047)) * 1024; float* orow = a.out + (size_t)row * 1024;
       f32x4 v[4]; float ss = 0.f;
 #pragma unroll
-      for (int j = 0; j < 4; ++j) { v[j] = *(const f32x4*)(hr + lane * 4 + 256 * j); ss += (v[j][0] * v[j][0] + v[j][1] * v[j][1]) + (v[j][2] * v[j][2] + v[j][3] * v[j][3]); }
+      for (int j = 0; j < 4; ++j) { const u32x2 w = *(const u32x2*)(hr + lane * 4 + 256 * j); v[j] = (f32x4){bflo(w.x), bfhi(w.x), bflo(w.y), bfhi(w.y)}; ss += (v[j][0] * v[j][0] + v[j][1] * v[j][1]) + (v[j][2] * v[j][2] + v[j][3] * v[j][3]); }
       const float rs = rsqrtf(wave_sum64(ss) * (1.f / 1024.f) + EPS_N);
 #pragma unroll
-      for (int j = 0; j < 4; ++j) *(f32x4*)(hr + lane * 4 + 256 * j) = v[j] * rs * *(const f32x4*)(gf + lane * 4 + 256 * j); }
+      for (int j = 0; j < 4; ++j) *(f32x4*)(orow + lane * 4 + 256 * j) = v[j] * rs * *(const f32x4*)(gf + lane * 4 + 256 * j); }
   }
 }
 
@@ -886,21 +1069,28 @@
   XcdBarrier bar; bar.bar = (unsigned*)(a.ws + WS_CTL) + 4096; bar.x = 0; bar.st = nullptr;
   const int lo = a.ph_lo, hi = a.ph_hi;
   if (hi - lo > 1) bar = xcd_barrier_post((unsigned*)(a.ws + WS_CTL) + 4096, MISC + 8);
-#define RUN(k) do { if (lo <= (k) && (k) < hi) { run_phase<k>(a, lds, tid, lane, wave, G, bx, vcu); if ((k) + 1 < hi) xcd_barrier(bar); } } while (0)
-  RUN(0); RUN(1); RUN(2); RUN(3); RUN(4); RUN(5); RUN(6); RUN(7); RUN(8); RUN(9); RUN(10); RUN(11); RUN(12); RUN(13); RUN(14); RUN(15); RUN(16); RUN(17); RUN(18);
+#ifndef MK_DUP
+#define MK_DUP 0
+#endif
+#define RUN(k) do { if (lo <= (k) && (k) < hi) { run_phase<k>(a, lds, tid, lane, wave, G, bx, vcu); if ((k) != 20 && hi - lo > 1) xcd_barrier(bar); \
+    if constexpr (((MK_DUP) >> (k)) & 1) { run_phase<k>(a, lds, tid, lane, wave, G, bx, vcu); xcd_barrier(bar); } } } while (0)
+  RUN(0); RUN(1); RUN(2); RUN(3); RUN(4); RUN(5); RUN(6); RUN(7); RUN(23); RUN(24); RUN(9); RUN(10); RUN(11); RUN(25); RUN(26); RUN(13); RUN(14); RUN(22); RUN(15); RUN(16); RUN(17); RUN(18); RUN(19); RUN(20);
+#ifdef MK_XBAR
+  for (int i = 0; i < MK_XBAR; ++i) xcd_barrier(bar);
+#endif
 #undef RUN
 }
 
 #ifndef MK_SINGLE
-#define MK_SINGLE 0
+#define MK_SINGLE 1
 #endif
 static void mk_launch(void* const* d_in, void* d_out, void* d_ws, hipStream_t stream) {
   static int ok = 0;
   if (!ok) { if (hipFuncSetAttribute((const void*)mega_fwd, hipFuncAttributeMaxDynamicSharedMemorySize, LDS_BYTES) != hipSuccess) { fprintf(stderr, "hipFuncSetAttribute failed\n"); return; } ok = 1; }
   (void)hipMemsetAsync((char*)d_ws + WS_CTL, 0, CTL_BYTES, stream);
   MArgs a{}; for (int i = 0; i < 32; ++i) a.in[i] = (const float*)d_in[i]; a.out = (float*)d_out; a.ws = (unsigned char*)d_ws;
-  if (MK_SINGLE) { a.ph_lo = 0; a.ph_hi = 19; hipLaunchKernelGGL(mega_fwd, dim3(256), dim3(512), LDS_BYTES, stream, a); }
-  else for (int p = 0; p < 19; ++p) { a.ph_lo = p; a.ph_hi = p + 1; hipLaunchKernelGGL(mega_fwd, dim3(256), dim3(512), LDS_BYTES, stream, a); }
+  if (MK_SINGLE) { a.ph_lo = 0; a.ph_hi = 27; hipLaunchKernelGGL(mega_fwd, dim3(256), dim3(512), LDS_BYTES, stream, a); }
+  else for (int p = 0; p < 21; ++p) { a.ph_lo = p; a.ph_hi = p + 1; hipLaunchKernelGGL(mega_fwd, dim3(256), dim3(512), LDS_BYTES, stream, a); }
 }
 extern "C" void kernel_launch(void* const* d_in, const int* in_sizes, int n_in, void* d_out, int out_size, void* d_ws, size_t ws_size, hipStream_t stream) {
   if (ws_size < WS_END) { fprintf(stderr, "kernel_launch: workspace too small (%zu < %zu)\n", ws_size, (size_t)WS_END); return; }
```

New measurement: 2.726 ms. 1.18x faster.
